# Optimization experiments

Hardware: AMD Instinct MI355X
Metric: run time of the kernel (lower is better)

Reference implementation:

```python
"""Hybrid gated-parallel decoder layer (Griffin-style merge of structurally different mixers).

Inputs:
  x   (BATCH, SEQ, D_MODEL) float32  residual stream
  mem (BATCH, MEM_LEN, D_MODEL) float32  fixed memory tokens
  plus per-layer parameters stacked on a leading DEPTH axis.
Output:
  (BATCH, SEQ, D_MODEL) float32 : final RMSNorm of the residual stream after DEPTH layers.

Each layer: h = RMSNorm(x); one combined input projection of h is partitioned into
  [pool input | pool SiLU gate | retention q | k | v | retention SiLU gate |
   memory query | memory SiLU gate | merge gate pool | merge gate ret | merge gate mem].
Branch A: causal multi-scale average pooling (windows 2/4/8/16 on four channel groups,
  cumulative-sum form, minus the token), per-group linear map, per-channel scale.
Branch B: multi-scale retention (per-head decay gamma_h = 1 - 2^(-5-h)), rotary on q/k,
  chunkwise-recurrent form, per-head RMS group norm.
Branch C: 4-head cross-attention into the memory tokens.
Each branch output is multiplied by SiLU(its gate path), projected to D_MODEL, the three
branches are merged with per-channel sigmoid gates, then one output projection and a residual add.
"""
import jax, jax.numpy as jnp
from jax import lax
import numpy as np

D_MODEL = 4096
BATCH = 1
SEQ = 8192
DEPTH = 1

MEM_LEN = 256

POOL_WINDOWS = (2, 4, 8, 16)
POOL_GROUPS = 4
POOL_WIDTH = D_MODEL
POOL_GROUP_DIM = POOL_WIDTH // POOL_GROUPS

RET_QK_DIM = 256
RET_HEADS = D_MODEL // RET_QK_DIM
RET_V_DIM = 2 * RET_QK_DIM
RET_QK_WIDTH = RET_HEADS * RET_QK_DIM
RET_V_WIDTH = RET_HEADS * RET_V_DIM
RET_CHUNK = 128

MEM_HEADS = 4
MEM_WIDTH = D_MODEL
MEM_HEAD_DIM = MEM_WIDTH // MEM_HEADS

ROPE_BASE = 10000.0
NORM_EPS = 1e-6

IN_SPLITS = (POOL_WIDTH, POOL_WIDTH,
             RET_QK_WIDTH, RET_QK_WIDTH, RET_V_WIDTH, RET_V_WIDTH,
             MEM_WIDTH, MEM_WIDTH,
             D_MODEL, D_MODEL, D_MODEL)
IN_WIDTH = sum(IN_SPLITS)
IN_OFFSETS = tuple(int(o) for o in np.cumsum(IN_SPLITS)[:-1])


def rmsnorm(x, g):
    xf = x.astype(jnp.float32)
    y = xf * lax.rsqrt(jnp.mean(xf * xf, axis=-1, keepdims=True) + NORM_EPS)
    return (y * g.astype(jnp.float32)).astype(x.dtype)


def causal_multiscale_pool(u, w_group, scale):
    """u: (B,S,POOL_WIDTH). Trailing-window means (clipped at sequence start) minus token,
    per-group linear map, per-channel scale."""
    B, S, W = u.shape
    uf = u.astype(jnp.float32)
    c = jnp.concatenate([jnp.zeros((B, 1, W), jnp.float32), jnp.cumsum(uf, axis=1)], axis=1)
    c = c.reshape(B, S + 1, POOL_GROUPS, POOL_GROUP_DIM)
    t = jnp.arange(S)
    pooled = []
    for gi, w in enumerate(POOL_WINDOWS):
        cg = c[:, :, gi]
        lo = cg[:, jnp.maximum(t + 1 - w, 0)]
        cnt = jnp.minimum(t + 1, w).astype(jnp.float32)
        pooled.append((cg[:, 1:] - lo) / cnt[None, :, None])
    pooled = jnp.stack(pooled, axis=2)
    mixed = pooled - uf.reshape(B, S, POOL_GROUPS, POOL_GROUP_DIM)
    y = jnp.einsum('bsgd,gde->bsge', mixed, w_group.astype(jnp.float32))
    y = y.reshape(B, S, W) * scale.astype(jnp.float32)
    return y.astype(u.dtype)


def rope(x, pos):
    """x: (B,S,H,d), rotary with half-split layout."""
    half = x.shape[-1] // 2
    inv = ROPE_BASE ** (-jnp.arange(half, dtype=jnp.float32) / half)
    ang = pos[:, None] * inv[None, :]
    cos = jnp.cos(ang)[None, :, None, :]
    sin = jnp.sin(ang)[None, :, None, :]
    xf = x.astype(jnp.float32)
    x1, x2 = xf[..., :half], xf[..., half:]
    return jnp.concatenate([x1 * cos - x2 * sin, x2 * cos + x1 * sin], axis=-1)


def chunkwise_retention(q, k, v):
    """q,k: (B,S,H,dk) float32; v: (B,S,H,dv). Returns (B,S,H,dv) float32.
    o_t = sum_{s<=t} gamma_h^(t-s) (q_t . k_s) v_s, computed chunk by chunk with a carried state."""
    B, S, H, dk = q.shape
    dv = v.shape[-1]
    C = RET_CHUNK
    N = S // C
    lg = jnp.log1p(-(2.0 ** (-5.0 - jnp.arange(H, dtype=jnp.float32))))
    idx = jnp.arange(C, dtype=jnp.float32)
    diff = idx[:, None] - idx[None, :]
    intra = jnp.where(diff >= 0, jnp.exp(jnp.maximum(diff, 0.0)[None] * lg[:, None, None]), 0.0)
    q_decay = jnp.exp((idx + 1.0)[None, :] * lg[:, None])
    k_decay = jnp.exp((C - 1.0 - idx)[None, :] * lg[:, None])
    chunk_decay = jnp.exp(C * lg)

    def to_chunks(a):
        d = a.shape[-1]
        return a.astype(jnp.float32).reshape(B, N, C, H, d).transpose(1, 0, 3, 2, 4)

    def step(state, xs):
        qc, kc, vc = xs
        scores = jnp.einsum('bhid,bhjd->bhij', qc, kc) * intra[None]
        inner = jnp.einsum('bhij,bhje->bhie', scores, vc)
        cross = jnp.einsum('bhid,bhde->bhie', qc * q_decay[None, :, :, None], state)
        new_state = state * chunk_decay[None, :, None, None] + jnp.einsum(
            'bhjd,bhje->bhde', kc * k_decay[None, :, :, None], vc)
        return new_state, inner + cross

    s0 = jnp.zeros((B, H, dk, dv), jnp.float32)
    _, o = lax.scan(step, s0, (to_chunks(q), to_chunks(k), to_chunks(v)))
    return o.transpose(1, 0, 3, 2, 4).reshape(B, S, H, dv)


def memory_cross_attention(qm, km, vm):
    """qm: (B,S,Hm,dm); km, vm: (B,M,Hm,dm)."""
    scores = jnp.einsum('bshd,bmhd->bhsm', qm.astype(jnp.float32), km.astype(jnp.float32))
    p = jax.nn.softmax(scores * (MEM_HEAD_DIM ** -0.5), axis=-1)
    return jnp.einsum('bhsm,bmhd->bshd', p.astype(vm.dtype), vm)


def setup_inputs(seed: int = 0) -> dict:
    key = jax.random.key(seed)
    ks = jax.random.split(key, 16)
    f32 = jnp.float32

    def nrm(k, shape, fan_in):
        return jax.random.normal(k, shape, f32) * (fan_in ** -0.5)

    return {
        "x": jax.random.normal(ks[0], (BATCH, SEQ, D_MODEL), f32),
        "mem": jax.random.normal(ks[1], (BATCH, MEM_LEN, D_MODEL), f32),
        "norm_in": 1.0 + 0.02 * jax.random.normal(ks[2], (DEPTH, D_MODEL), f32),
        "norm_mem": 1.0 + 0.02 * jax.random.normal(ks[3], (DEPTH, D_MODEL), f32),
        "w_in": nrm(ks[4], (DEPTH, D_MODEL, IN_WIDTH), D_MODEL),
        "w_pool_group": nrm(ks[5], (DEPTH, POOL_GROUPS, POOL_GROUP_DIM, POOL_GROUP_DIM), POOL_GROUP_DIM),
        "pool_scale": 1.0 + 0.02 * jax.random.normal(ks[6], (DEPTH, POOL_WIDTH), f32),
        "w_mem_k": nrm(ks[7], (DEPTH, D_MODEL, MEM_WIDTH), D_MODEL),
        "w_mem_v": nrm(ks[8], (DEPTH, D_MODEL, MEM_WIDTH), D_MODEL),
        "w_proj_pool": nrm(ks[9], (DEPTH, POOL_WIDTH, D_MODEL), POOL_WIDTH),
        "w_proj_ret": nrm(ks[10], (DEPTH, RET_V_WIDTH, D_MODEL), RET_V_WIDTH),
        "w_proj_mem": nrm(ks[11], (DEPTH, MEM_WIDTH, D_MODEL), MEM_WIDTH),
        "w_out": nrm(ks[12], (DEPTH, D_MODEL, D_MODEL), D_MODEL),
        "norm_f": 1.0 + 0.02 * jax.random.normal(ks[13], (D_MODEL,), f32),
    }


def reference(x, mem, norm_in, norm_mem, w_in, w_pool_group, pool_scale, w_mem_k, w_mem_v,
              w_proj_pool, w_proj_ret, w_proj_mem, w_out, norm_f):
    B, S, _ = x.shape
    M = mem.shape[1]
    pos = jnp.arange(S, dtype=jnp.float32)
    for l in range(DEPTH):
        h = rmsnorm(x, norm_in[l])
        z = h @ w_in[l]
        (u_pool, g_pool, q, k, v, g_ret, q_mem, g_mem,
         a_pool, a_ret, a_mem) = jnp.split(z, IN_OFFSETS, axis=-1)

        pool_out = causal_multiscale_pool(u_pool, w_pool_group[l], pool_scale[l]) * jax.nn.silu(g_pool)
        branch_pool = pool_out @ w_proj_pool[l]

        qh = rope(q.reshape(B, S, RET_HEADS, RET_QK_DIM), pos)
        kh = rope(k.reshape(B, S, RET_HEADS, RET_QK_DIM), pos) * (RET_QK_DIM ** -0.5)
        vh = v.reshape(B, S, RET_HEADS, RET_V_DIM)
        o = chunkwise_retention(qh, kh, vh)
        o = o * lax.rsqrt(jnp.mean(o * o, axis=-1, keepdims=True) + NORM_EPS)
        ret_out = o.reshape(B, S, RET_V_WIDTH).astype(x.dtype) * jax.nn.silu(g_ret)
        branch_ret = ret_out @ w_proj_ret[l]

        memn = rmsnorm(mem, norm_mem[l])
        km = (memn @ w_mem_k[l]).reshape(B, M, MEM_HEADS, MEM_HEAD_DIM)
        vm = (memn @ w_mem_v[l]).reshape(B, M, MEM_HEADS, MEM_HEAD_DIM)
        mo = memory_cross_attention(q_mem.reshape(B, S, MEM_HEADS, MEM_HEAD_DIM), km, vm)
        mem_out = mo.reshape(B, S, MEM_WIDTH) * jax.nn.silu(g_mem)
        branch_mem = mem_out @ w_proj_mem[l]

        merged = (jax.nn.sigmoid(a_pool) * branch_pool
                  + jax.nn.sigmoid(a_ret) * branch_ret
                  + jax.nn.sigmoid(a_mem) * branch_mem)
        x = x + merged @ w_out[l]
    return rmsnorm(x, norm_f)
```

## Files before the change

kernel.hip:

```cpp
#include <hip/hip_runtime.h>
#include <cstdio>
#include <cstdint>

#define LAS __attribute__((address_space(3)))
#define GAS __attribute__((address_space(1)))
typedef unsigned short bf16_t;
typedef short bf16x8 __attribute__((ext_vector_type(8)));
typedef float f32x4 __attribute__((ext_vector_type(4)));
typedef float f32x2 __attribute__((ext_vector_type(2)));
typedef unsigned u32x4 __attribute__((ext_vector_type(4)));
typedef unsigned u32x2 __attribute__((ext_vector_type(2)));

constexpr int SEQ = 8192, DM = 4096, MEML = 256, LDZ = 45056;
constexpr int NH = 16, DK = 256, DV = 512, CH = 256, NCH = SEQ / CH;
constexpr int ZO_U = 0, ZO_SGP = 4096, ZO_Q = 8192, ZO_K = 12288, ZO_SGR = 16384, ZO_QM = 24576, ZO_SGM = 28672, ZO_AP = 32768, ZO_AR = 36864, ZO_AM = 40960;
constexpr float NORM_EPS = 1e-6f;
constexpr int NWAVES = 8;

__device__ const float c_lg2g[16] = {
    -4.580368961e-02f, -2.272007650e-02f, -1.131531323e-02f, -5.646563141e-03f, -2.820519062e-03f, -1.409570255e-03f, -7.046129766e-04f, -3.522634716e-04f,
    -1.761209843e-04f, -8.805780458e-05f, -4.402823044e-05f, -2.201394726e-05f, -1.100693164e-05f, -5.503455325e-06f, -2.751725038e-06f, -1.375861863e-06f};
__device__ const float c_inv[128] = {
    1.000000000e+00f, 9.305720329e-01f, 8.659643531e-01f, 8.058421612e-01f, 7.498942018e-01f, 6.978305578e-01f, 6.493816376e-01f, 6.042963862e-01f, 5.623413324e-01f, 5.232990980e-01f, 4.869675338e-01f, 4.531583786e-01f, 4.216965139e-01f, 3.924189806e-01f, 3.651741147e-01f, 3.398208320e-01f,
    3.162277639e-01f, 2.942727208e-01f, 2.738419771e-01f, 2.548296750e-01f, 2.371373773e-01f, 2.206734121e-01f, 2.053525001e-01f, 1.910952926e-01f, 1.778279394e-01f, 1.654817164e-01f, 1.539926529e-01f, 1.433012635e-01f, 1.333521456e-01f, 1.240937784e-01f, 1.154781953e-01f, 1.074607819e-01f,
    1.000000015e-01f, 9.305720776e-02f, 8.659642935e-02f, 8.058422059e-02f, 7.498942316e-02f, 6.978306174e-02f, 6.493816525e-02f, 6.042964011e-02f, 5.623413250e-02f, 5.232991278e-02f, 4.869675264e-02f, 4.531583562e-02f, 4.216964915e-02f, 3.924189880e-02f, 3.651741147e-02f, 3.398208320e-02f,
    3.162277490e-02f, 2.942727134e-02f, 2.738419548e-02f, 2.548296750e-02f, 2.371373773e-02f, 2.206734009e-02f, 2.053525113e-02f, 1.910953037e-02f, 1.778279431e-02f, 1.654817164e-02f, 1.539926510e-02f, 1.433012541e-02f, 1.333521400e-02f, 1.240937784e-02f, 1.154781971e-02f, 1.074607857e-02f,
    9.999999776e-03f, 9.305720218e-03f, 8.659643121e-03f, 8.058422245e-03f, 7.498942316e-03f, 6.978305988e-03f, 6.493816152e-03f, 6.042963825e-03f, 5.623413250e-03f, 5.232991185e-03f, 4.869675264e-03f, 4.531583749e-03f, 4.216964822e-03f, 3.924189601e-03f, 3.651741194e-03f, 3.398208413e-03f,
    3.162277630e-03f, 2.942727180e-03f, 2.738419687e-03f, 2.548296703e-03f, 2.371373819e-03f, 2.206734149e-03f, 2.053525066e-03f, 1.910952968e-03f, 1.778279431e-03f, 1.654817141e-03f, 1.539926510e-03f, 1.433012541e-03f, 1.333521446e-03f, 1.240937738e-03f, 1.154782018e-03f, 1.074607833e-03f,
    1.000000047e-03f, 9.305720450e-04f, 8.659643354e-04f, 8.058421663e-04f, 7.498941850e-04f, 6.978305755e-04f, 6.493816036e-04f, 6.042963942e-04f, 5.623413017e-04f, 5.232990952e-04f, 4.869675322e-04f, 4.531583691e-04f, 4.216965172e-04f, 3.924189659e-04f, 3.651741135e-04f, 3.398208355e-04f,
    3.162277571e-04f, 2.942727297e-04f, 2.738419571e-04f, 2.548296761e-04f, 2.371373703e-04f, 2.206734061e-04f, 2.053525095e-04f, 1.910952997e-04f, 1.778279402e-04f, 1.654817170e-04f, 1.539926598e-04f, 1.433012512e-04f, 1.333521504e-04f, 1.240937709e-04f, 1.154782003e-04f, 1.074607862e-04f};

constexpr size_t MiB = 1u << 20;
constexpr size_t WS_CTL = 0, CTL_ZERO_BYTES = 4 * MiB;
constexpr int CW_BAR = 4096;
constexpr size_t CTL_RS = 1 * MiB;
constexpr size_t CTL_RSM = 1 * MiB + 512 * 1024;
constexpr size_t CTL_RSO = 1 * MiB + 768 * 1024;
constexpr size_t WS_WTA = CTL_ZERO_BYTES;
constexpr size_t WS_WTV = WS_WTA + (size_t)LDZ * DM * 2;
constexpr size_t WS_WG = WS_WTV + (size_t)8192 * DM * 2;
constexpr size_t WS_WK = WS_WG + (size_t)4 * 1024 * 1024 * 2;
constexpr size_t WS_WV = WS_WK + (size_t)DM * DM * 2;
constexpr size_t WS_WPP = WS_WV + (size_t)DM * DM * 2;
constexpr size_t WS_WPR = WS_WPP + (size_t)DM * DM * 2;
constexpr size_t WS_WPM = WS_WPR + (size_t)DM * 8192 * 2;
constexpr size_t WS_WO = WS_WPM + (size_t)DM * DM * 2;
constexpr size_t WS_H = WS_WO + (size_t)DM * DM * 2;
constexpr size_t WS_MEMN = WS_H + (size_t)SEQ * DM * 2;
constexpr size_t WS_ROPE = WS_MEMN + (size_t)MEML * DM * 2;
constexpr size_t WS_Z = WS_ROPE + (size_t)2 * SEQ * 128 * 4;
constexpr size_t WS_VS = WS_Z + (size_t)SEQ * LDZ * 2;
constexpr size_t WS_PQ = WS_VS + (size_t)NH * NCH * 512 * 512 * 2;
constexpr size_t WS_KDT = WS_PQ + (size_t)NH * SEQ * 512 * 2;
constexpr size_t WS_KVT = WS_KDT + (size_t)NH * NCH * 256 * 256 * 2;
constexpr size_t WS_O = WS_KVT + (size_t)NH * NCH * 512 * 256 * 2;
constexpr size_t WS_RETOUT = WS_O + (size_t)SEQ * 8192 * 2;
constexpr size_t WS_MIXED = WS_RETOUT + (size_t)SEQ * 8192 * 2;
constexpr size_t WS_POOLOUT = WS_MIXED + (size_t)SEQ * DM * 2;
constexpr size_t WS_MEMOUT = WS_POOLOUT + (size_t)SEQ * DM * 2;
constexpr size_t WS_KM = WS_MEMOUT + (size_t)SEQ * DM * 2;
constexpr size_t WS_VMT = WS_KM + (size_t)MEML * DM * 2;
constexpr size_t WS_PM = WS_VMT + (size_t)MEML * DM * 2;
constexpr size_t WS_MG = WS_PM + (size_t)4 * SEQ * 256 * 2;
constexpr size_t WS_MERGED = WS_MG + (size_t)SEQ * DM * 4;
constexpr size_t WS_END = WS_MERGED + (size_t)SEQ * DM * 2;

constexpr int RING_BYTES = 131072;
constexpr int LDSCTL_OFF = RING_BYTES, MISC_OFF = LDSCTL_OFF + 320;
constexpr int LDS_BYTES = 147456;

__device__ __forceinline__ unsigned cvt_pk_bf16(float lo, float hi) { unsigned r; asm volatile("v_cvt_pk_bf16_f32 %0, %1, %2" : "=v"(r) : "v"(lo), "v"(hi)); return r; }
__device__ __forceinline__ float bf_lo(unsigned w) { return __uint_as_float(w << 16); }
__device__ __forceinline__ float bf_hi(unsigned w) { return __uint_as_float(w & 0xffff0000u); }
__device__ __forceinline__ f32x4 bf4_lo(u32x4 g) { return (f32x4){bf_lo(g.x), bf_hi(g.x), bf_lo(g.y), bf_hi(g.y)}; }
__device__ __forceinline__ f32x4 bf4_hi(u32x4 g) { return (f32x4){bf_lo(g.z), bf_hi(g.z), bf_lo(g.w), bf_hi(g.w)}; }
__device__ __forceinline__ u32x4 pack8(f32x4 a, f32x4 b) { u32x4 w; w.x = cvt_pk_bf16(a[0], a[1]); w.y = cvt_pk_bf16(a[2], a[3]); w.z = cvt_pk_bf16(b[0], b[1]); w.w = cvt_pk_bf16(b[2], b[3]); return w; }
__device__ __forceinline__ float sigm(float x) { return __builtin_amdgcn_rcpf(1.0f + __builtin_amdgcn_exp2f(-1.44269504f * x)); }
__device__ __forceinline__ void atomic_addf(float* p, float v) { (void)__hip_atomic_fetch_add(p, v, __ATOMIC_RELAXED, __HIP_MEMORY_SCOPE_AGENT); }
__device__ __forceinline__ int lane_id() { int l = (int)__builtin_amdgcn_mbcnt_hi(~0u, __builtin_amdgcn_mbcnt_lo(~0u, 0u)); asm volatile("" : "+v"(l)); return l; }
__device__ __forceinline__ float wave_sum(float v) {
#pragma unroll
    for (int o = 1; o < 64; o <<= 1) v += __shfl_xor(v, o);
    return v;
}

namespace pg8 {
constexpr int BM = 256, BK = 64, HALF = 128, HTB = HALF * BK * 2, STAGE_BYTES = 8 * HTB, NXCD = 8, WGM = 8;
__host__ __device__ __forceinline__ int lds_byte(int r, int c) { const int st = (r >> 4) * 2 + (c >> 5), rr = r & 15, cc = c & 31, ob = rr * 64 + cc * 2; return st * 1024 + (ob ^ (((ob >> 9) & 1) << 5)); }
__host__ __device__ __forceinline__ void stage_rc(int b, int& R, int& C) { const int st = b / 1024, sb = b % 1024, swz = sb ^ (((sb >> 9) & 1) << 5); R = (st >> 1) * 16 + swz / 64; C = (st & 1) * 32 + (swz % 64) / 2; }
__host__ __device__ __forceinline__ int perm32(int rho) { const int n = rho >> 4, i = rho & 15; return 8 * (i >> 2) + 4 * n + (i & 3); }

struct Unit { int pm, pn, b; };

struct StaticOrder {
    int nM, nN, nwg, G, c;
    __device__ void init(int nM_, int nN_, int G_, int c_) { nM = nM_; nN = nN_; nwg = nM * nN; G = G_; c = c_; }
    __device__ bool next(int i, Unit& u) const {
        const long L = (long)i * G + c; if (L >= nwg) return false;
        int wgid = (int)L; { const int q = nwg / NXCD, r = nwg % NXCD, xcd = wgid % NXCD, off = wgid / NXCD; wgid = (xcd < r ? xcd * (q + 1) : r * (q + 1) + (xcd - r) * q) + off; }
        const int nig = WGM * nN, gid = wgid / nig, fm = gid * WGM, gsz = (nM - fm) < WGM ? (nM - fm) : WGM;
        u.pm = fm + ((wgid % nig) % gsz); u.pn = (wgid % nig) / gsz; u.b = 0; return true;
    }
    __device__ __forceinline__ void a_ready(const Unit&) const {}
    __device__ __forceinline__ void done(const Unit&) const {}
};
struct BatchOrder {
    int nM, nN, total, G, c;
    __device__ void init(int nb, int nM_, int nN_, int G_, int c_) { nM = nM_; nN = nN_; total = nb * nM * nN; G = G_; c = c_; }
    __device__ bool next(int i, Unit& u) const {
        const int L = i * G + c; if (L >= total) return false;
        u.pn = L % nN; const int t = L / nN; u.pm = t % nM; u.b = t / nM; return true;
    }
    __device__ __forceinline__ void a_ready(const Unit&) const {}
    __device__ __forceinline__ void done(const Unit&) const {}
};
template <int LDA, int LDB, int NT, int A_PM, int A_PN, int A_B, int B_PM, int B_PN, int B_B>
struct Prob {
    const bf16_t* A; const bf16_t* B;
    static constexpr int lda = LDA, ldb = LDB, nt = NT;
    __device__ __forceinline__ const char* a_base(const Unit& u) const { return (const char*)(A + (u.pm * A_PM + u.pn * A_PN + u.b * A_B)); }
    __device__ __forceinline__ const char* b_base(const Unit& u) const { return (const char*)(B + (u.pm * B_PM + u.pn * B_PN + u.b * B_B)); }
};

template <class ProbT, class Epi, class Sched, bool ALIGN_EPI = true>
__device__ __forceinline__ void gemm_phase(LAS unsigned char* lds, const int wid, const ProbT P, const Sched& S, const Epi& E) {
    const int lane = lane_id(), tid = wid * 64 + lane, wr = wid >> 2, wc = wid & 3, fr = lane & 15, fq = lane >> 4;
    constexpr int nt = ProbT::nt;
    unsigned voffA[2], voffB[2];
#pragma unroll
    for (int i = 0; i < 2; ++i) { int R, C; stage_rc(tid * 16 + i * 8192, R, C); const int Rb = Epi::PERM ? ((R & ~31) + perm32(R & 31)) : R;
        voffA[i] = (unsigned)(R * ProbT::lda + C) * 2u; voffB[i] = (unsigned)(Rb * ProbT::ldb + C) * 2u; }
    const size_t kstep = (size_t)(BK * 2);
    constexpr size_t hstepA = (size_t)HALF * ProbT::lda * 2, hstepB = (size_t)HALF * ProbT::ldb * 2;
    const unsigned ldsw = (unsigned)wid * 1024u;
    const int aoff = lds_byte(wr * 64 + fr, fq * 8), boff = lds_byte(wc * 32 + fr, fq * 8);
#define PG8_SA(b, h) (((b) * 2 + (h)) * HTB)
#define PG8_SB(b, h) ((4 + (b) * 2 + (h)) * HTB)
#define PG8_STAGE(bufoff, gbase, voff) do { _Pragma("unroll") for (int _i = 0; _i < 2; ++_i) \
        __builtin_amdgcn_global_load_lds((const unsigned*)((const char*)(gbase) + (voff)[_i]), (LAS unsigned*)(lds + (bufoff) + ldsw + _i * 8192), 16, 0, 0); } while (0)
#define PG8_LDA(dst, b, h) do { _Pragma("unroll") for (int m = 0; m < 4; ++m) _Pragma("unroll") for (int k = 0; k < 2; ++k) dst[m][k] = *(const LAS bf16x8*)(lds + PG8_SA(b, h) + aoff + m * 2048 + k * 1024); } while (0)
#define PG8_LDB(dst, b, h) do { _Pragma("unroll") for (int n = 0; n < 2; ++n) _Pragma("unroll") for (int k = 0; k < 2; ++k) dst[n][k] = *(const LAS bf16x8*)(lds + PG8_SB(b, h) + boff + n * 2048 + k * 1024); } while (0)
#define PG8_MMA(ai, bj, At, Bt) do { __builtin_amdgcn_s_setprio(1); _Pragma("unroll") for (int m = 0; m < 4; ++m) _Pragma("unroll") for (int n = 0; n < 2; ++n) _Pragma("unroll") for (int k = 0; k < 2; ++k) \
        acc[ai][bj][m][n] = __builtin_amdgcn_mfma_f32_16x16x32_bf16(Bt[n][k], At[m][k], acc[ai][bj][m][n], 0, 0, 0); __builtin_amdgcn_s_setprio(0); } while (0)
#define PG8_WAIT_V(n) asm volatile("s_waitcnt vmcnt(" #n ")" ::: "memory")
#define PG8_WAIT_L(n) asm volatile("s_waitcnt lgkmcnt(" #n ")" ::: "memory")
#define PG8_BAR __builtin_amdgcn_s_barrier()
#define PG8_SCHED __builtin_amdgcn_sched_barrier(0)
    Unit cur, nxt; int ui = 0;
    if (!S.next(0, cur)) return;
    f32x4 acc[2][2][4][2];
#pragma unroll
    for (int a = 0; a < 2; ++a)
#pragma unroll
        for (int b = 0; b < 2; ++b)
#pragma unroll
            for (int m = 0; m < 4; ++m)
#pragma unroll
                for (int n = 0; n < 2; ++n) acc[a][b][m][n] = (f32x4){0.f, 0.f, 0.f, 0.f};
    bf16x8 At[4][2], B0[2][2], B1[2][2];
    const char* cA = P.a_base(cur); const char* cB = P.b_base(cur);
    S.a_ready(cur);
    PG8_STAGE(PG8_SB(0, 0), cB, voffB); PG8_STAGE(PG8_SB(0, 1), cB + hstepB, voffB); PG8_STAGE(PG8_SA(0, 0), cA, voffA); PG8_STAGE(PG8_SA(0, 1), cA + hstepA, voffA);
    if (wr == 1) PG8_BAR;
    PG8_WAIT_V(2); PG8_BAR;
    PG8_STAGE(PG8_SB(1, 0), cB + kstep, voffB); PG8_STAGE(PG8_SA(1, 0), cA + kstep, voffA); PG8_STAGE(PG8_SB(1, 1), cB + hstepB + kstep, voffB);
    PG8_WAIT_V(6); PG8_BAR;
    for (;;) {
        const bool has_next = S.next(ui + 1, nxt);
        const char* nA = has_next ? P.a_base(nxt) : cA; const char* nB = has_next ? P.b_base(nxt) : cB;
        for (int t = 0; t < nt; t += 2) {
            const bool last = (t == nt - 2);
            const char* a1 = cA + (size_t)(t + 1) * kstep;
            const char* a2 = last ? nA : cA + (size_t)(t + 2) * kstep; const char* b2 = last ? nB : cB + (size_t)(t + 2) * kstep;
            const char* a3 = a2 + kstep; const char* b3 = b2 + kstep;
            if (last && has_next) S.a_ready(nxt);
            PG8_LDB(B0, 0, 0); PG8_LDB(B1, 0, 1); PG8_SCHED; PG8_LDA(At, 0, 0); PG8_STAGE(PG8_SA(1, 1), a1 + hstepA, voffA);
            PG8_WAIT_V(8); PG8_WAIT_L(0); PG8_BAR; PG8_MMA(0, 0, At, B0); PG8_MMA(0, 1, At, B1); PG8_BAR; PG8_SCHED;
            PG8_LDA(At, 0, 1); PG8_STAGE(PG8_SB(0, 0), b2, voffB); PG8_STAGE(PG8_SB(0, 1), b2 + hstepB, voffB); PG8_STAGE(PG8_SA(0, 0), a2, voffA);
            PG8_WAIT_V(8); PG8_WAIT_L(0); PG8_BAR; PG8_MMA(1, 0, At, B0); PG8_MMA(1, 1, At, B1); PG8_BAR; PG8_SCHED;
            PG8_LDB(B0, 1, 0); PG8_LDB(B1, 1, 1); PG8_SCHED; PG8_LDA(At, 1, 0); PG8_STAGE(PG8_SA(0, 1), a2 + hstepA, voffA);
            PG8_WAIT_V(8); PG8_WAIT_L(0); PG8_BAR; PG8_MMA(0, 0, At, B0); PG8_MMA(0, 1, At, B1); PG8_BAR; PG8_SCHED;
            PG8_LDA(At, 1, 1); PG8_STAGE(PG8_SB(1, 0), b3, voffB); PG8_STAGE(PG8_SB(1, 1), b3 + hstepB, voffB); PG8_STAGE(PG8_SA(1, 0), a3, voffA);
            PG8_WAIT_V(8); PG8_WAIT_L(0); PG8_BAR; PG8_MMA(1, 0, At, B0); PG8_MMA(1, 1, At, B1); PG8_BAR; PG8_SCHED;
        }
        if constexpr (ALIGN_EPI) { if (wr == 0) PG8_BAR; }
        E(acc, cur, wr, wc); S.done(cur);
        if (!has_next) break;
#pragma unroll
        for (int a = 0; a < 2; ++a)
#pragma unroll
            for (int b = 0; b < 2; ++b)
#pragma unroll
                for (int m = 0; m < 4; ++m)
#pragma unroll
                    for (int n = 0; n < 2; ++n) acc[a][b][m][n] = (f32x4){0.f, 0.f, 0.f, 0.f};
        cur = nxt; cA = nA; cB = nB; ++ui;
        if constexpr (ALIGN_EPI) { if (wr == 1) PG8_BAR; }
    }
    PG8_WAIT_V(0);
    if constexpr (!ALIGN_EPI) { if (wr == 0) PG8_BAR; }
    PG8_BAR;
#undef PG8_SA
#undef PG8_SB
#undef PG8_STAGE
#undef PG8_LDA
#undef PG8_LDB
#undef PG8_MMA
#undef PG8_WAIT_V
#undef PG8_WAIT_L
#undef PG8_BAR
#undef PG8_SCHED
}

typedef const f32x4 (&AccRef)[2][2][4][2];
#define ROWG(ai, m) ({ int _r = (ai) * 128 + (m) * 16; asm volatile("" : "+v"(_r)); _r; })

struct EpiPlain {
    static constexpr bool PERM = true;
    bf16_t* O; int ldc, sb, spm, spn;
    __device__ __forceinline__ void operator()(AccRef acc, const Unit& u, int wr, int wc) const {
        const int lane_ = lane_id(), fr = lane_ & 15, fq = lane_ >> 4;
        bf16_t* base = O + (u.b * sb + u.pm * spm + u.pn * spn) + (wr * 64 + fr) * ldc + wc * 32 + fq * 8;
#pragma unroll
        for (int ai = 0; ai < 2; ++ai)
#pragma unroll
            for (int m = 0; m < 4; ++m)
#pragma unroll
                for (int bj = 0; bj < 2; ++bj) *(u32x4*)(base + (size_t)(ai * 128 + m * 16) * ldc + bj * 128) = pack8(acc[ai][bj][m][0], acc[ai][bj][m][1]);
    }
};

struct EpiMain {
    static constexpr bool PERM = true;
    bf16_t* Z; bf16_t* PQ; bf16_t* KdT; const float* ropec; const float* ropes;
    __device__ __forceinline__ void operator()(AccRef acc, const Unit& u, int wr, int wc) const {
        const int lane_ = lane_id(), fr = lane_ & 15, fq = lane_ >> 4;
        const int pn = u.pn, lr0 = wr * 64 + fr, lc = wc * 32 + fq * 8;
        bf16_t* zb = Z + (size_t)(u.pm * 256 + lr0) * LDZ + pn * 256 + lc;
        if (pn >= 32 && pn < 64) {
            const bool isk = pn >= 48; const int head = (pn - 32) & 15; const float lg = c_lg2g[head];
#pragma unroll
            for (int ai = 0; ai < 2; ++ai)
#pragma unroll
                for (int m = 0; m < 4; ++m) {
                    const int rg = ROWG(ai, m), il = lr0 + rg, row = u.pm * 256 + il;
                    const f32x4 c0 = *(const f32x4*)(ropec + (size_t)row * 128 + lc), c1 = *(const f32x4*)(ropec + (size_t)row * 128 + lc + 4);
                    const f32x4 s0 = *(const f32x4*)(ropes + (size_t)row * 128 + lc), s1 = *(const f32x4*)(ropes + (size_t)row * 128 + lc + 4);
                    const f32x4 x10 = acc[ai][0][m][0], x11 = acc[ai][0][m][1], x20 = acc[ai][1][m][0], x21 = acc[ai][1][m][1];
                    const f32x4 y10 = x10 * c0 - x20 * s0, y11 = x11 * c1 - x21 * s1, y20 = x20 * c0 + x10 * s0, y21 = x21 * c1 + x11 * s1;
                    bf16_t* zr = zb + (size_t)rg * LDZ;
                    *(u32x4*)zr = pack8(y10, y11); *(u32x4*)(zr + 128) = pack8(y20, y21);
                    if (!isk) {
                        const float dq = __builtin_amdgcn_exp2f((float)(il + 1) * lg);
                        bf16_t* pq = PQ + ((size_t)head * SEQ + row) * 512 + 256 + lc;
                        *(u32x4*)pq = pack8(y10 * dq, y11 * dq); *(u32x4*)(pq + 128) = pack8(y20 * dq, y21 * dq);
                    } else {
                        const float dk = __builtin_amdgcn_exp2f((float)(255 - il) * lg);
                        bf16_t* kt = KdT + ((size_t)(head * NCH + u.pm) * 256 + lc) * 256 + il;
                        const u32x4 w1 = pack8(y10 * dk, y11 * dk), w2 = pack8(y20 * dk, y21 * dk);
                        kt[0 * 256] = (bf16_t)(w1.x & 0xffffu); kt[1 * 256] = (bf16_t)(w1.x >> 16); kt[2 * 256] = (bf16_t)(w1.y & 0xffffu); kt[3 * 256] = (bf16_t)(w1.y >> 16);
                        kt[4 * 256] = (bf16_t)(w1.z & 0xffffu); kt[5 * 256] = (bf16_t)(w1.z >> 16); kt[6 * 256] = (bf16_t)(w1.w & 0xffffu); kt[7 * 256] = (bf16_t)(w1.w >> 16);
                        bf16_t* kt2 = kt + 128 * 256;
                        kt2[0 * 256] = (bf16_t)(w2.x & 0xffffu); kt2[1 * 256] = (bf16_t)(w2.x >> 16); kt2[2 * 256] = (bf16_t)(w2.y & 0xffffu); kt2[3 * 256] = (bf16_t)(w2.y >> 16);
                        kt2[4 * 256] = (bf16_t)(w2.z & 0xffffu); kt2[5 * 256] = (bf16_t)(w2.z >> 16); kt2[6 * 256] = (bf16_t)(w2.w & 0xffffu); kt2[7 * 256] = (bf16_t)(w2.w >> 16);
                    }
                    asm volatile("" ::: "memory");
                }
        } else {
            const int act = (pn < 16) ? 0 : (pn < 96) ? 1 : (pn < 112) ? 0 : (pn < 128) ? 1 : 2;
#pragma unroll
            for (int ai = 0; ai < 2; ++ai)
#pragma unroll
                for (int m = 0; m < 4; ++m) { const int rg = ROWG(ai, m);
#pragma unroll
                    for (int bj = 0; bj < 2; ++bj) {
                        f32x4 v0 = acc[ai][bj][m][0], v1 = acc[ai][bj][m][1];
#pragma unroll
                        for (int e = 0; e < 4; ++e) { const float s0 = sigm(v0[e]), s1 = sigm(v1[e]);
                            v0[e] = act == 0 ? v0[e] : (act == 1 ? v0[e] * s0 : s0); v1[e] = act == 0 ? v1[e] : (act == 1 ? v1[e] * s1 : s1); }
                        *(u32x4*)(zb + (size_t)rg * LDZ + bj * 128) = pack8(v0, v1);
                    }
                    asm volatile("" ::: "memory"); }
        }
    }
};

struct EpiVt {
    static constexpr bool PERM = true;
    bf16_t* VS;
    __device__ __forceinline__ void operator()(AccRef acc, const Unit& u, int wr, int wc) const {
        const int lane_ = lane_id(), fr = lane_ & 15, fq = lane_ >> 4;
        bf16_t* base = VS + ((size_t)((u.pm >> 1) * NCH + u.pn) * 512 + (u.pm & 1) * 256 + wr * 64 + fr) * 512 + wc * 32 + fq * 8;
#pragma unroll
        for (int ai = 0; ai < 2; ++ai)
#pragma unroll
            for (int m = 0; m < 4; ++m)
#pragma unroll
                for (int bj = 0; bj < 2; ++bj) *(u32x4*)(base + (size_t)(ai * 128 + m * 16) * 512 + bj * 128) = pack8(acc[ai][bj][m][0], acc[ai][bj][m][1]);
    }
};

struct EpiScores {
    static constexpr bool PERM = true;
    bf16_t* PQ;
    __device__ __forceinline__ void operator()(AccRef acc, const Unit& u, int wr, int wc) const {
        const int lane_ = lane_id(), fr = lane_ & 15, fq = lane_ >> 4;
        const float lg = c_lg2g[u.b]; const int lr0 = wr * 64 + fr, lc = wc * 32 + fq * 8;
        bf16_t* base = PQ + ((size_t)u.b * SEQ + u.pm * 256 + lr0) * 512 + lc;
        float gp[8];
#pragma unroll
        for (int e = 0; e < 8; ++e) gp[e] = __builtin_amdgcn_exp2f((float)(7 - e) * lg);
#pragma unroll
        for (int ai = 0; ai < 2; ++ai)
#pragma unroll
            for (int m = 0; m < 4; ++m) { const int rg = ROWG(ai, m);
#pragma unroll
                for (int bj = 0; bj < 2; ++bj) {
                    const int dd = (lr0 + rg) - (lc + bj * 128);
                    const float g0 = __builtin_amdgcn_exp2f((float)(dd - 7) * lg);
                    f32x4 v0 = acc[ai][bj][m][0], v1 = acc[ai][bj][m][1];
#pragma unroll
                    for (int e = 0; e < 4; ++e) { v0[e] = (dd - e) >= 0 ? v0[e] * (g0 * gp[e]) : 0.f; v1[e] = (dd - 4 - e) >= 0 ? v1[e] * (g0 * gp[4 + e]) : 0.f; }
                    *(u32x4*)(base + (size_t)rg * 512 + bj * 128) = pack8(v0, v1);
                }
                asm volatile("" ::: "memory");
            }
    }
};

struct EpiRetOut {
    static constexpr bool PERM = true;
    bf16_t* O; float* RS;
    __device__ __forceinline__ void operator()(AccRef acc, const Unit& u, int wr, int wc) const {
        const int lane_ = lane_id(), fr = lane_ & 15, fq = lane_ >> 4;
        const int row0 = u.pm * 256 + wr * 64 + fr;
        bf16_t* base = O + (size_t)row0 * 8192 + u.b * 512 + u.pn * 256 + wc * 32 + fq * 8;
#pragma unroll
        for (int ai = 0; ai < 2; ++ai)
#pragma unroll
            for (int m = 0; m < 4; ++m) { const int rg = ROWG(ai, m);
                float s = 0.f;
#pragma unroll
                for (int bj = 0; bj < 2; ++bj) { const f32x4 v0 = acc[ai][bj][m][0], v1 = acc[ai][bj][m][1];
                    s += (v0[0] * v0[0] + v0[1] * v0[1]) + (v0[2] * v0[2] + v0[3] * v0[3]) + (v1[0] * v1[0] + v1[1] * v1[1]) + (v1[2] * v1[2] + v1[3] * v1[3]);
                    *(u32x4*)(base + (size_t)rg * 8192 + bj * 128) = pack8(v0, v1); }
                s += __shfl_xor(s, 16); s += __shfl_xor(s, 32);
                if (fq == 0) atomic_addf(RS + (size_t)u.b * SEQ + row0 + rg, s);
                asm volatile("" ::: "memory");
            }
    }
};

struct EpiMemS {
    static constexpr bool PERM = true;
    bf16_t* Pm; float* RSm;
    __device__ __forceinline__ void operator()(AccRef acc, const Unit& u, int wr, int wc) const {
        const int lane_ = lane_id(), fr = lane_ & 15, fq = lane_ >> 4;
        const int row0 = u.pm * 256 + wr * 64 + fr;
        bf16_t* base = Pm + ((size_t)u.b * SEQ + row0) * 256 + wc * 32 + fq * 8;
#pragma unroll
        for (int ai = 0; ai < 2; ++ai)
#pragma unroll
            for (int m = 0; m < 4; ++m) { const int rg = ROWG(ai, m);
                float s = 0.f;
#pragma unroll
                for (int bj = 0; bj < 2; ++bj) { f32x4 v0 = acc[ai][bj][m][0], v1 = acc[ai][bj][m][1];
#pragma unroll
                    for (int e = 0; e < 4; ++e) { v0[e] = __builtin_amdgcn_exp2f(fminf(v0[e], 80.f) * 1.44269504f); v1[e] = __builtin_amdgcn_exp2f(fminf(v1[e], 80.f) * 1.44269504f); }
                    const u32x4 w = pack8(v0, v1);
                    s += (bf_lo(w.x) + bf_hi(w.x)) + (bf_lo(w.y) + bf_hi(w.y)) + (bf_lo(w.z) + bf_hi(w.z)) + (bf_lo(w.w) + bf_hi(w.w));
                    *(u32x4*)(base + (size_t)rg * 256 + bj * 128) = w; }
                s += __shfl_xor(s, 16); s += __shfl_xor(s, 32);
                if (fq == 0) atomic_addf(RSm + (size_t)u.b * SEQ + row0 + rg, s);
                asm volatile("" ::: "memory");
            }
    }
};

struct EpiMemPV {
    static constexpr bool PERM = true;
    const float* RSm; const bf16_t* Zg; bf16_t* Out;
    __device__ __forceinline__ void operator()(AccRef acc, const Unit& u, int wr, int wc) const {
        const int lane_ = lane_id(), fr = lane_ & 15, fq = lane_ >> 4;
        const int row0 = u.pm * 256 + wr * 64 + fr, col0 = u.b * 1024 + u.pn * 256 + wc * 32 + fq * 8;
#pragma unroll
        for (int ai = 0; ai < 2; ++ai)
#pragma unroll
            for (int m = 0; m < 4; ++m) { const int row = row0 + ROWG(ai, m);
                const float rinv = 1.0f / RSm[(size_t)u.b * SEQ + row];
#pragma unroll
                for (int bj = 0; bj < 2; ++bj) { const u32x4 g = *(const u32x4*)(Zg + (size_t)row * LDZ + col0 + bj * 128);
                    *(u32x4*)(Out + (size_t)row * DM + col0 + bj * 128) = pack8(acc[ai][bj][m][0] * rinv * bf4_lo(g), acc[ai][bj][m][1] * rinv * bf4_hi(g)); }
                asm volatile("" ::: "memory"); }
    }
};

struct EpiPool {
    static constexpr bool PERM = true;
    const float* scale; const bf16_t* Zg; bf16_t* Out;
    __device__ __forceinline__ void operator()(AccRef acc, const Unit& u, int wr, int wc) const {
        const int lane_ = lane_id(), fr = lane_ & 15, fq = lane_ >> 4;
        const int row0 = u.pm * 256 + wr * 64 + fr, col0 = u.b * 1024 + u.pn * 256 + wc * 32 + fq * 8;
        f32x4 sc[2][2];
#pragma unroll
        for (int bj = 0; bj < 2; ++bj) { sc[bj][0] = *(const f32x4*)(scale + col0 + bj * 128); sc[bj][1] = *(const f32x4*)(scale + col0 + bj * 128 + 4); }
#pragma unroll
        for (int ai = 0; ai < 2; ++ai)
#pragma unroll
            for (int m = 0; m < 4; ++m) { const int row = row0 + ROWG(ai, m);
#pragma unroll
                for (int bj = 0; bj < 2; ++bj) { const u32x4 g = *(const u32x4*)(Zg + (size_t)row * LDZ + col0 + bj * 128);
                    *(u32x4*)(Out + (size_t)row * DM + col0 + bj * 128) = pack8(acc[ai][bj][m][0] * sc[bj][0] * bf4_lo(g), acc[ai][bj][m][1] * sc[bj][1] * bf4_hi(g)); }
                asm volatile("" ::: "memory"); }
    }
};

template <int STAGE> struct EpiProj {
    static constexpr bool PERM = true;
    const bf16_t* Zg; float* Mg; bf16_t* Merged;
    __device__ __forceinline__ void operator()(AccRef acc, const Unit& u, int wr, int wc) const {
        const int lane_ = lane_id(), fr = lane_ & 15, fq = lane_ >> 4;
        const int row0 = u.pm * 256 + wr * 64 + fr, col0 = u.pn * 256 + wc * 32 + fq * 8;
#pragma unroll
        for (int ai = 0; ai < 2; ++ai)
#pragma unroll
            for (int m = 0; m < 4; ++m) { const int row = row0 + ROWG(ai, m);
#pragma unroll
                for (int bj = 0; bj < 2; ++bj) { const u32x4 g = *(const u32x4*)(Zg + (size_t)row * LDZ + col0 + bj * 128);
                    f32x4 v0 = acc[ai][bj][m][0] * bf4_lo(g), v1 = acc[ai][bj][m][1] * bf4_hi(g);
                    float* mp = Mg + (size_t)row * DM + col0 + bj * 128;
                    if (STAGE > 0) { v0 += *(const f32x4*)mp; v1 += *(const f32x4*)(mp + 4); }
                    if (STAGE < 2) { *(f32x4*)mp = v0; *(f32x4*)(mp + 4) = v1; }
                    else *(u32x4*)(Merged + (size_t)row * DM + col0 + bj * 128) = pack8(v0, v1); }
                asm volatile("" ::: "memory"); }
    }
};

struct EpiOutProj {
    static constexpr bool PERM = false;
    const float* x; float* out; float* RSo;
    __device__ __forceinline__ void operator()(AccRef acc, const Unit& u, int wr, int wc) const {
        const int lane_ = lane_id(), fr = lane_ & 15, fq = lane_ >> 4;
        const int row0 = u.pm * 256 + wr * 64 + fr, col0 = u.pn * 256 + wc * 32 + fq * 4;
#pragma unroll
        for (int ai = 0; ai < 2; ++ai)
#pragma unroll
            for (int m = 0; m < 4; ++m) { const int row = row0 + ROWG(ai, m); float s = 0.f;
#pragma unroll
                for (int bj = 0; bj < 2; ++bj)
#pragma unroll
                    for (int n = 0; n < 2; ++n) { const size_t off = (size_t)row * DM + col0 + bj * 128 + n * 16;
                        const f32x4 v = *(const f32x4*)(x + off) + acc[ai][bj][m][n]; *(f32x4*)(out + off) = v;
                        s += (v[0] * v[0] + v[1] * v[1]) + (v[2] * v[2] + v[3] * v[3]); }
                s += __shfl_xor(s, 16); s += __shfl_xor(s, 32);
                if (fq == 0) atomic_addf(RSo + row, s);
                asm volatile("" ::: "memory"); }
    }
};
}

#define XB_TMO      128
#define XB_XCNT(j)  (256  + 64 * (j))
#define XB_XSUB(j)  (1280 + 64 * (j))
#define XB_XGEN(j)  (2304 + 64 * (j))
#define XB_TOP      3328
#define XB_TOPGEN   3392
#define XCD_BAR_WORDS 3456
#define XB_SPIN_CAP (1u << 18)
__device__ __forceinline__ unsigned xb_ld(unsigned* p)              { return __hip_atomic_load(p, __ATOMIC_RELAXED, __HIP_MEMORY_SCOPE_AGENT); }
__device__ __forceinline__ unsigned xb_add(unsigned* p, unsigned v) { return __hip_atomic_fetch_add(p, v, __ATOMIC_RELAXED, __HIP_MEMORY_SCOPE_AGENT); }
__device__ __forceinline__ unsigned xb_xcc_id() { return (unsigned)__builtin_amdgcn_s_getreg((3 << 11) | 20) & 0xFu; }
#define XB_SPIN(cond, bar) do { unsigned _sp = 0; while (cond) { __builtin_amdgcn_s_sleep(1); \
    if ((++_sp & 255u) == 0u) { if (xb_ld(&(bar)[XB_TMO])) break; if (_sp > XB_SPIN_CAP) { atomicAdd(&(bar)[XB_TMO], 1u); break; } } } } while (0)
struct XcdBarrier { unsigned* bar; unsigned x; volatile LAS unsigned* st; };
__device__ __forceinline__ XcdBarrier xcd_barrier_post(unsigned* bar, volatile LAS unsigned* st, bool leader) {
    XcdBarrier b; b.bar = bar; b.x = xb_xcc_id(); b.st = st;
    if (leader) (void)xb_add(&bar[XB_XCNT(b.x)], 1u);
    return b;
}
__device__ __forceinline__ void xcd_barrier_complete(unsigned* bar, unsigned x, unsigned& nloc, unsigned& nx) {
    const unsigned G = gridDim.x * gridDim.y * gridDim.z;
    unsigned sum, cnt, mine, sp = 0u;
    for (;;) {
        sum = 0u; cnt = 0u; mine = 0u;
#pragma unroll
        for (unsigned j = 0; j < 16; ++j) { const unsigned c = xb_ld(&bar[XB_XCNT(j)]); sum += c; cnt += (c > 0u) ? 1u : 0u; mine = (j == x) ? c : mine; }
        if (sum == G) break;
        __builtin_amdgcn_s_sleep(1);
        if ((++sp & 255u) == 0u) { if (xb_ld(&bar[XB_TMO])) break; if (sp > XB_SPIN_CAP) { atomicAdd(&bar[XB_TMO], 1u); break; } }
    }
    nloc = mine > 0u ? mine : 1u; nx = cnt > 0u ? cnt : 1u;
}
__device__ __forceinline__ void xcd_barrier(const XcdBarrier& b, bool leader) {
    asm volatile("s_waitcnt vmcnt(0)" ::: "memory");
    __syncthreads();
    if (leader) {
        unsigned* bar = b.bar;
        __builtin_amdgcn_s_waitcnt(0);
        unsigned nloc = b.st[0], nx = b.st[1];
        if (nloc == 0u) { xcd_barrier_complete(bar, b.x, nloc, nx); b.st[0] = nloc; b.st[1] = nx; }
        const unsigned old = xb_add(&bar[XB_XSUB(b.x)], 1u);
        const unsigned gen = old / nloc;
        if (old + 1u == (gen + 1u) * nloc) {
            __builtin_amdgcn_fence(__ATOMIC_RELEASE, "agent");
            asm volatile("s_waitcnt vmcnt(0)" ::: "memory");
            const unsigned og = xb_add(&bar[XB_TOP], 1u);
            const unsigned tg = og / nx;
            if (og + 1u == (tg + 1u) * nx) xb_add(&bar[XB_TOPGEN], 1u);
            else XB_SPIN(xb_ld(&bar[XB_TOPGEN]) == tg, bar);
            __builtin_amdgcn_fence(__ATOMIC_ACQUIRE, "agent");
            xb_add(&bar[XB_XGEN(b.x)], 1u);
            asm volatile("s_waitcnt vmcnt(0)" ::: "memory");
        } else {
            XB_SPIN(xb_ld(&bar[XB_XGEN(b.x)]) == gen, bar);
            __builtin_amdgcn_fence(__ATOMIC_ACQUIRE, "agent");
            asm volatile("s_waitcnt vmcnt(0)" ::: "memory");
        }
    }
    __syncthreads();
}

#define LDS_WAIT() asm volatile("s_waitcnt lgkmcnt(0)" ::: "memory")
__device__ __forceinline__ void transpose_item(const float* W, int ldw, int col0, int k0, bf16_t* WT, int ldt, int row0, float scale, LAS float* scr, int lane) {
#pragma unroll 8
    for (int i = 0; i < 32; ++i) { const int kk = 2 * i + (lane >> 5); scr[kk * 33 + (lane & 31)] = W[(size_t)(k0 + kk) * ldw + col0 + (lane & 31)]; }
    LDS_WAIT(); asm volatile("" ::: "memory");
    const int c = lane & 7;
#pragma unroll
    for (int j = 0; j < 4; ++j) { const int n = (lane >> 3) + 8 * j; const LAS float* s = scr + (8 * c) * 33 + n;
        u32x4 o; o.x = cvt_pk_bf16(s[0 * 33] * scale, s[1 * 33] * scale); o.y = cvt_pk_bf16(s[2 * 33] * scale, s[3 * 33] * scale); o.z = cvt_pk_bf16(s[4 * 33] * scale, s[5 * 33] * scale); o.w = cvt_pk_bf16(s[6 * 33] * scale, s[7 * 33] * scale);
        *(u32x4*)(WT + (size_t)(row0 + n) * ldt + k0 + 8 * c) = o; }
    LDS_WAIT(); asm volatile("" ::: "memory");
}
__device__ __forceinline__ void transpose_job(const float* W, int K, int ldw, int coff, int ncols, bf16_t* WT, int roff, float scale, LAS float* scr, int lane, int gw, int ngw) {
    const int nblk = ncols / 32, items = (K / 64) * nblk;
    for (int it = gw; it < items; it += ngw) { const int kb = it / nblk, nb = it % nblk;
        transpose_item(W, ldw, coff + 32 * nb, 64 * kb, WT, K, roff + 32 * nb, scale, scr, lane); }
}
__device__ __forceinline__ void rms_row_to_bf16(const float* xrow, const float* g, bf16_t* orow, int lane) {
    const f32x4* xr = (const f32x4*)xrow + lane; const f32x4* gr = (const f32x4*)g + lane;
    f32x4 v[16]; float s = 0.f;
#pragma unroll
    for (int j = 0; j < 16; ++j) { v[j] = xr[64 * j]; s += (v[j][0] * v[j][0] + v[j][1] * v[j][1]) + (v[j][2] * v[j][2] + v[j][3] * v[j][3]); }
    const float rstd = 1.0f / sqrtf(wave_sum(s) * (1.0f / DM) + NORM_EPS);
    u32x2* o8 = (u32x2*)orow + lane;
#pragma unroll
    for (int j = 0; j < 16; ++j) { const f32x4 gg = gr[64 * j]; u32x2 w; w.x = cvt_pk_bf16(v[j][0] * rstd * gg[0], v[j][1] * rstd * gg[1]); w.y = cvt_pk_bf16(v[j][2] * rstd * gg[2], v[j][3] * rstd * gg[3]); o8[64 * j] = w; }
}

struct Args { const float* in[14]; float* out; unsigned char* ws; };
#define WSP(type, off) ((type*)(ws + (off)))
__global__ void __launch_bounds__(NWAVES * 64, 2) fwd(Args args) {
    extern __shared__ __attribute__((aligned(16))) unsigned char lds_raw[];
    LAS unsigned char* lds = (LAS unsigned char*)lds_raw;
    const int G = gridDim.x, bx = blockIdx.x;
    unsigned char* const ws = args.ws;
    unsigned* const ctl = (unsigned*)(ws + WS_CTL);
    using pg8::Prob; using pg8::gemm_phase;

    const int wave = __builtin_amdgcn_readfirstlane((int)threadIdx.x >> 6);
    for (int u = threadIdx.x; u < (LDS_BYTES - LDSCTL_OFF) / 4; u += NWAVES * 64) ((LAS unsigned*)(lds + LDSCTL_OFF))[u] = 0u;
    __syncthreads();
    (void)xcd_barrier_post(ctl + CW_BAR, (volatile LAS unsigned*)(lds + MISC_OFF) + 8, wave == 0 && lane_id() == 0);
#define GRID_BAR() do { XcdBarrier _b; _b.bar = (unsigned*)(args.ws + WS_CTL) + CW_BAR; _b.x = xb_xcc_id(); _b.st = (volatile LAS unsigned*)(lds + MISC_OFF) + 8; xcd_barrier(_b, wave == 0 && lane_id() == 0); } while (0)
#define TIDS() const int lane = lane_id(), tid = wave * 64 + lane; \
    const int gw = bx * NWAVES + wave, ngw = G * NWAVES; const size_t gt = (size_t)bx * (NWAVES * 64) + tid, ngt = (size_t)G * (NWAVES * 64); (void)lane; (void)gw; (void)ngw; (void)gt; (void)ngt

    {
        TIDS();
        const float* w_in = args.in[4];
        LAS float* scr = (LAS float*)(lds + wave * 16384);
        bf16_t* WtA = WSP(bf16_t, WS_WTA);
        transpose_job(w_in, DM, 53248, 0, 12288, WtA, 0, 1.0f, scr, lane, gw, ngw);
        transpose_job(w_in, DM, 53248, 12288, 4096, WtA, 12288, 0.0625f, scr, lane, gw, ngw);
        transpose_job(w_in, DM, 53248, 16384, 8192, WSP(bf16_t, WS_WTV), 0, 1.0f, scr, lane, gw, ngw);
        transpose_job(w_in, DM, 53248, 24576, 8192, WtA, 16384, 1.0f, scr, lane, gw, ngw);
        transpose_job(w_in, DM, 53248, 32768, 4096, WtA, 24576, 0.03125f, scr, lane, gw, ngw);
        transpose_job(w_in, DM, 53248, 36864, 16384, WtA, 28672, 1.0f, scr, lane, gw, ngw);
#pragma unroll 1
        for (int g = 0; g < 4; ++g) transpose_job(args.in[5] + (size_t)g * 1024 * 1024, 1024, 1024, 0, 1024, WSP(bf16_t, WS_WG) + (size_t)g * 1024 * 1024, 0, 1.0f, scr, lane, gw, ngw);
        transpose_job(args.in[7], DM, DM, 0, DM, WSP(bf16_t, WS_WK), 0, 1.0f, scr, lane, gw, ngw);
        transpose_job(args.in[8], DM, DM, 0, DM, WSP(bf16_t, WS_WV), 0, 1.0f, scr, lane, gw, ngw);
        transpose_job(args.in[9], DM, DM, 0, DM, WSP(bf16_t, WS_WPP), 0, 1.0f, scr, lane, gw, ngw);
        transpose_job(args.in[10], 8192, DM, 0, DM, WSP(bf16_t, WS_WPR), 0, 1.0f, scr, lane, gw, ngw);
        transpose_job(args.in[11], DM, DM, 0, DM, WSP(bf16_t, WS_WPM), 0, 1.0f, scr, lane, gw, ngw);
        transpose_job(args.in[12], DM, DM, 0, DM, WSP(bf16_t, WS_WO), 0, 1.0f, scr, lane, gw, ngw);
        for (int m = gw; m < SEQ + MEML; m += ngw) {
            if (m < SEQ) rms_row_to_bf16(args.in[0] + (size_t)m * DM, args.in[2], WSP(bf16_t, WS_H) + (size_t)m * DM, lane);
            else rms_row_to_bf16(args.in[1] + (size_t)(m - SEQ) * DM, args.in[3], WSP(bf16_t, WS_MEMN) + (size_t)(m - SEQ) * DM, lane);
        }
        float* ropec = WSP(float, WS_ROPE); float* ropes = ropec + (size_t)SEQ * 128;
        for (size_t i = gt; i < (size_t)SEQ * 128; i += ngt) {
            const int pos = (int)(i >> 7), fi = (int)(i & 127);
            const float ang = (float)pos * c_inv[fi];
            const double rev = (double)ang * 0.15915494309189533577; const float fr_ = (float)(rev - __builtin_rint(rev));
            ropec[i] = __builtin_amdgcn_cosf(fr_); ropes[i] = __builtin_amdgcn_sinf(fr_);
        }
    }
    GRID_BAR();

    {
        { Prob<DM, DM, DM / 64, 0, 0, 0, 0, 256 * DM, 0> p{WSP(bf16_t, WS_MEMN), WSP(bf16_t, WS_WK)}; pg8::BatchOrder S; S.init(1, 1, 16, G, bx);
          pg8::EpiPlain E{WSP(bf16_t, WS_KM), DM, 0, 0, 256}; gemm_phase(lds, wave, p, S, E); }
        { Prob<DM, DM, DM / 64, 256 * DM, 0, 0, 0, 0, 0> p{WSP(bf16_t, WS_WV), WSP(bf16_t, WS_MEMN)}; pg8::BatchOrder S; S.init(1, 16, 1, G, (bx + G - 16) % G);
          pg8::EpiPlain E{WSP(bf16_t, WS_VMT), 256, 0, 256 * 256, 0}; gemm_phase(lds, wave, p, S, E); }
        { Prob<DM, DM, DM / 64, 256 * DM, 0, 0, 0, 256 * DM, 0> p{WSP(bf16_t, WS_H), WSP(bf16_t, WS_WTA)}; pg8::StaticOrder S; S.init(SEQ / 256, LDZ / 256, G, bx);
          pg8::EpiMain E{WSP(bf16_t, WS_Z), WSP(bf16_t, WS_PQ), WSP(bf16_t, WS_KDT), WSP(float, WS_ROPE), WSP(float, WS_ROPE) + (size_t)SEQ * 128}; gemm_phase(lds, wave, p, S, E); }
        { Prob<DM, DM, DM / 64, 256 * DM, 0, 0, 0, 256 * DM, 0> p{WSP(bf16_t, WS_WTV), WSP(bf16_t, WS_H)}; pg8::StaticOrder S; S.init(8192 / 256, SEQ / 256, G, bx);
          pg8::EpiVt E{WSP(bf16_t, WS_VS)}; gemm_phase(lds, wave, p, S, E); }
    }
    GRID_BAR();

    {
        {
            TIDS();
            const bf16_t* Z = WSP(bf16_t, WS_Z); bf16_t* Mixed = WSP(bf16_t, WS_MIXED);
            for (size_t i = gt; i < (size_t)SEQ * 512; i += ngt) {
                const int c8 = (int)(i & 511), t = (int)(i >> 9), w = 2 << (c8 >> 7);
                const int lo = (t - w + 1) > 0 ? (t - w + 1) : 0;
                const bf16_t* up = Z + ZO_U + c8 * 8;
                f32x4 s0 = (f32x4){0.f, 0.f, 0.f, 0.f}, s1 = s0;
                for (int s = lo; s < t; ++s) { const u32x4 v = *(const u32x4*)(up + (size_t)s * LDZ); s0 += bf4_lo(v); s1 += bf4_hi(v); }
                const u32x4 vt = *(const u32x4*)(up + (size_t)t * LDZ); const f32x4 u0 = bf4_lo(vt), u1 = bf4_hi(vt);
                const float rc = 1.0f / (float)(t - lo + 1);
                *(u32x4*)(Mixed + (size_t)t * DM + c8 * 8) = pack8((s0 + u0) * rc - u0, (s1 + u1) * rc - u1);
            }
        }
        { Prob<512, 256, 4, 512 * 512, 256 * 512, NCH * 512 * 512, 256 * 256, 0, NCH * 256 * 256> p{WSP(bf16_t, WS_VS), WSP(bf16_t, WS_KDT)}; pg8::BatchOrder S; S.init(NH, NCH, 2, G, bx);
          pg8::EpiPlain E{WSP(bf16_t, WS_KVT), 256, NCH * 512 * 256, 512 * 256, 256 * 256}; gemm_phase(lds, wave, p, S, E); }
        { Prob<LDZ, LDZ, 4, 256 * LDZ, 0, 256, 256 * LDZ, 0, 256> p{WSP(bf16_t, WS_Z) + ZO_Q, WSP(bf16_t, WS_Z) + ZO_K}; pg8::BatchOrder S; S.init(NH, NCH, 1, G, bx);
          pg8::EpiScores E{WSP(bf16_t, WS_PQ)}; gemm_phase(lds, wave, p, S, E); }
        { Prob<LDZ, DM, 16, 256 * LDZ, 0, 1024, 0, 0, 1024> p{WSP(bf16_t, WS_Z) + ZO_QM, WSP(bf16_t, WS_KM)}; pg8::BatchOrder S; S.init(4, SEQ / 256, 1, G, bx);
          pg8::EpiMemS E{WSP(bf16_t, WS_PM), WSP(float, CTL_RSM)}; gemm_phase(lds, wave, p, S, E); }
    }
    GRID_BAR();

    {
        {
            TIDS();
            for (size_t i = gt; i < (size_t)NH * 512 * 32; i += ngt) {
                const int d8 = (int)(i & 31), e = (int)((i >> 5) & 511), h = (int)(i >> 14);
                const float gc = __builtin_amdgcn_exp2f(256.0f * c_lg2g[h]);
                f32x4 s0 = (f32x4){0.f, 0.f, 0.f, 0.f}, s1 = s0;
                const bf16_t* kv = WSP(bf16_t, WS_KVT) + ((size_t)(h * NCH) * 512 + e) * 256 + d8 * 8;
                bf16_t* st = WSP(bf16_t, WS_VS) + ((size_t)(h * NCH) * 512 + e) * 512 + 256 + d8 * 8;
#pragma unroll 4
                for (int n = 0; n < NCH; ++n) {
                    *(u32x4*)(st + (size_t)n * 512 * 512) = pack8(s0, s1);
                    const u32x4 v = *(const u32x4*)(kv + (size_t)n * 512 * 256);
                    s0 = s0 * gc + bf4_lo(v); s1 = s1 * gc + bf4_hi(v);
                }
            }
        }
        { Prob<DM, 1024, 16, 256 * DM, 0, 1024, 0, 256 * 1024, 1024 * 1024> p{WSP(bf16_t, WS_MIXED), WSP(bf16_t, WS_WG)}; pg8::BatchOrder S; S.init(4, SEQ / 256, 4, G, bx);
          pg8::EpiPool E{args.in[6], WSP(bf16_t, WS_Z) + ZO_SGP, WSP(bf16_t, WS_POOLOUT)}; gemm_phase(lds, wave, p, S, E); }
        { Prob<256, 256, 4, 256 * 256, 0, SEQ * 256, 0, 256 * 256, 1024 * 256> p{WSP(bf16_t, WS_PM), WSP(bf16_t, WS_VMT)}; pg8::BatchOrder S; S.init(4, SEQ / 256, 4, G, bx);
          pg8::EpiMemPV E{WSP(float, CTL_RSM), WSP(bf16_t, WS_Z) + ZO_SGM, WSP(bf16_t, WS_MEMOUT)}; gemm_phase(lds, wave, p, S, E); }
    }
    GRID_BAR();

    {
        Prob<512, 512, 8, 256 * 512, 0, SEQ * 512, 512 * 512, 256 * 512, NCH * 512 * 512> p{WSP(bf16_t, WS_PQ), WSP(bf16_t, WS_VS)}; pg8::BatchOrder S; S.init(NH, NCH, 2, G, bx);
        pg8::EpiRetOut E{WSP(bf16_t, WS_O), WSP(float, CTL_RS)}; gemm_phase(lds, wave, p, S, E);
    }
    GRID_BAR();

    {
        TIDS();
        const float* RS = WSP(float, CTL_RS); const bf16_t* Ob = WSP(bf16_t, WS_O); const bf16_t* Z = WSP(bf16_t, WS_Z); bf16_t* RetOut = WSP(bf16_t, WS_RETOUT);
        for (size_t i = gt; i < (size_t)SEQ * 1024; i += ngt) {
            const int c8 = (int)(i & 1023), t = (int)(i >> 10), h = c8 >> 6;
            const float rstd = 1.0f / sqrtf(RS[(size_t)h * SEQ + t] * (1.0f / DV) + NORM_EPS);
            const u32x4 o = *(const u32x4*)(Ob + (size_t)t * 8192 + c8 * 8), g = *(const u32x4*)(Z + (size_t)t * LDZ + ZO_SGR + c8 * 8);
            *(u32x4*)(RetOut + (size_t)t * 8192 + c8 * 8) = pack8(bf4_lo(o) * rstd * bf4_lo(g), bf4_hi(o) * rstd * bf4_hi(g));
        }
    }
    GRID_BAR();

    {
        { Prob<DM, DM, DM / 64, 256 * DM, 0, 0, 0, 256 * DM, 0> p{WSP(bf16_t, WS_POOLOUT), WSP(bf16_t, WS_WPP)}; pg8::StaticOrder S; S.init(SEQ / 256, DM / 256, G, bx);
          pg8::EpiProj<0> E{WSP(bf16_t, WS_Z) + ZO_AP, WSP(float, WS_MG), WSP(bf16_t, WS_MERGED)}; gemm_phase(lds, wave, p, S, E); }
        { Prob<8192, 8192, 8192 / 64, 256 * 8192, 0, 0, 0, 256 * 8192, 0> p{WSP(bf16_t, WS_RETOUT), WSP(bf16_t, WS_WPR)}; pg8::StaticOrder S; S.init(SEQ / 256, DM / 256, G, bx);
          pg8::EpiProj<1> E{WSP(bf16_t, WS_Z) + ZO_AR, WSP(float, WS_MG), WSP(bf16_t, WS_MERGED)}; gemm_phase(lds, wave, p, S, E); }
        { Prob<DM, DM, DM / 64, 256 * DM, 0, 0, 0, 256 * DM, 0> p{WSP(bf16_t, WS_MEMOUT), WSP(bf16_t, WS_WPM)}; pg8::StaticOrder S; S.init(SEQ / 256, DM / 256, G, bx);
          pg8::EpiProj<2> E{WSP(bf16_t, WS_Z) + ZO_AM, WSP(float, WS_MG), WSP(bf16_t, WS_MERGED)}; gemm_phase(lds, wave, p, S, E); }
    }
    GRID_BAR();

    {
        Prob<DM, DM, DM / 64, 256 * DM, 0, 0, 0, 256 * DM, 0> p{WSP(bf16_t, WS_MERGED), WSP(bf16_t, WS_WO)}; pg8::StaticOrder S; S.init(SEQ / 256, DM / 256, G, bx);
        pg8::EpiOutProj E{args.in[0], args.out, WSP(float, CTL_RSO)}; gemm_phase(lds, wave, p, S, E);
    }
    GRID_BAR();

    {
        TIDS();
        const bool bad = xb_ld(ctl + CW_BAR + XB_TMO) != 0u;
        const float* RSo = WSP(float, CTL_RSO); const float* norm_f = args.in[13]; float* out = args.out;
        for (size_t i = gt; i < (size_t)SEQ * 1024; i += ngt) {
            const int c4 = (int)(i & 1023), t = (int)(i >> 10);
            const float rstd = 1.0f / sqrtf(RSo[t] * (1.0f / DM) + NORM_EPS);
            f32x4 v = *(const f32x4*)(out + (size_t)t * DM + c4 * 4) * rstd * *(const f32x4*)(norm_f + c4 * 4);
            if (bad) v = (f32x4){__builtin_nanf(""), __builtin_nanf(""), __builtin_nanf(""), __builtin_nanf("")};
            *(f32x4*)(out + (size_t)t * DM + c4 * 4) = v;
        }
    }
}

extern "C" void kernel_launch(void* const* d_in, const int* in_sizes, int n_in, void* d_out, int out_size, void* d_ws, size_t ws_size, hipStream_t stream) {
    static int grid = 0;
    if (grid == 0) {
        if (n_in != 14 || out_size != SEQ * DM || ws_size < WS_END) { fprintf(stderr, "kernel_launch: unexpected shapes (n_in %d, out %d, ws %zu < %zu); nothing launched\n", n_in, out_size, ws_size, (size_t)WS_END); grid = -1; return; }
        int dev = 0, cus = 0, per_cu = 0;
        if (hipGetDevice(&dev) != hipSuccess || hipDeviceGetAttribute(&cus, hipDeviceAttributeMultiprocessorCount, dev) != hipSuccess) { grid = -1; return; }
        if (hipFuncSetAttribute((const void*)fwd, hipFuncAttributeMaxDynamicSharedMemorySize, LDS_BYTES) != hipSuccess) { fprintf(stderr, "kernel_launch: hipFuncSetAttribute failed\n"); grid = -1; return; }
        if (hipOccupancyMaxActiveBlocksPerMultiprocessor(&per_cu, (const void*)fwd, NWAVES * 64, LDS_BYTES) != hipSuccess || per_cu < 1) fprintf(stderr, "kernel_launch: occupancy query reports %d\n", per_cu);
        (void)hipGetLastError();
        grid = cus;
    }
    if (grid < 0) return;
    (void)in_sizes;
    if (hipMemsetAsync((char*)d_ws + WS_CTL, 0, CTL_ZERO_BYTES, stream) != hipSuccess) return;
    Args a{};
    for (int i = 0; i < 14; ++i) a.in[i] = (const float*)d_in[i];
    a.out = (float*)d_out; a.ws = (unsigned char*)d_ws;
    hipLaunchKernelGGL(fwd, dim3(grid), dim3(NWAVES * 64), LDS_BYTES, stream, a);
}
```

Baseline: 5.215 ms.

## Retune GEMM pipeline, widen transposes, batch elementwise loads, and rebalance phase grouping

New measurement: 5.060 ms. -3.0%, faster.

```diff
diff --git a/kernel.hip b/kernel.hip
--- a/kernel.hip
+++ b/kernel.hip
@@ -1,6 +1,12 @@
 #include <hip/hip_runtime.h>
 #include <cstdio>
 #include <cstdint>
+#ifndef BIG_ALIGN
+#define BIG_ALIGN true
+#endif
+#ifndef BIG_SP2
+#define BIG_SP2 true
+#endif
 
 #define LAS __attribute__((address_space(3)))
 #define GAS __attribute__((address_space(1)))
@@ -63,10 +69,14 @@
 constexpr size_t WS_PM = WS_VMT + (size_t)MEML * DM * 2;
 constexpr size_t WS_MG = WS_PM + (size_t)4 * SEQ * 256 * 2;
 constexpr size_t WS_MERGED = WS_MG + (size_t)SEQ * DM * 4;
-constexpr size_t WS_END = WS_MERGED + (size_t)SEQ * DM * 2;
+constexpr size_t WS_KMP = WS_MERGED + (size_t)SEQ * DM * 2;
+constexpr size_t WS_VMTP = WS_KMP + (size_t)8 * MEML * DM * 4;
+constexpr size_t WS_END = WS_VMTP + (size_t)8 * MEML * DM * 4;
 
 constexpr int RING_BYTES = 131072;
-constexpr int LDSCTL_OFF = RING_BYTES, MISC_OFF = LDSCTL_OFF + 320;
+constexpr int TR_TILE_BYTES = 64 * 65 * 4;
+constexpr int LDSCTL_OFF = 8 * TR_TILE_BYTES, MISC_OFF = LDSCTL_OFF + 320;
+static_assert(LDSCTL_OFF >= RING_BYTES, "LDS map");
 constexpr int LDS_BYTES = 147456;
 
 __device__ __forceinline__ unsigned cvt_pk_bf16(float lo, float hi) { unsigned r; asm volatile("v_cvt_pk_bf16_f32 %0, %1, %2" : "=v"(r) : "v"(lo), "v"(hi)); return r; }
@@ -78,9 +88,10 @@
 __device__ __forceinline__ float sigm(float x) { return __builtin_amdgcn_rcpf(1.0f + __builtin_amdgcn_exp2f(-1.44269504f * x)); }
 __device__ __forceinline__ void atomic_addf(float* p, float v) { (void)__hip_atomic_fetch_add(p, v, __ATOMIC_RELAXED, __HIP_MEMORY_SCOPE_AGENT); }
 __device__ __forceinline__ int lane_id() { int l = (int)__builtin_amdgcn_mbcnt_hi(~0u, __builtin_amdgcn_mbcnt_lo(~0u, 0u)); asm volatile("" : "+v"(l)); return l; }
-__device__ __forceinline__ float wave_sum(float v) {
-#pragma unroll
-    for (int o = 1; o < 64; o <<= 1) v += __shfl_xor(v, o);
+__device__ __forceinline__ float shx(float v, int lane, int mask) { return __int_as_float(__builtin_amdgcn_ds_bpermute((lane ^ mask) << 2, __float_as_int(v))); }
+__device__ __forceinline__ float wave_sum(float v, int lane) {
+#pragma unroll
+    for (int o = 1; o < 64; o <<= 1) v += shx(v, lane, o);
     return v;
 }
 
@@ -122,7 +133,7 @@
     __device__ __forceinline__ const char* b_base(const Unit& u) const { return (const char*)(B + (u.pm * B_PM + u.pn * B_PN + u.b * B_B)); }
 };
 
-template <class ProbT, class Epi, class Sched, bool ALIGN_EPI = true>
+template <bool ALIGN_EPI = true, bool SP2 = true, class ProbT, class Epi, class Sched>
 __device__ __forceinline__ void gemm_phase(LAS unsigned char* lds, const int wid, const ProbT P, const Sched& S, const Epi& E) {
     const int lane = lane_id(), tid = wid * 64 + lane, wr = wid >> 2, wc = wid & 3, fr = lane & 15, fq = lane >> 4;
     constexpr int nt = ProbT::nt;
@@ -160,11 +171,19 @@
     bf16x8 At[4][2], B0[2][2], B1[2][2];
     const char* cA = P.a_base(cur); const char* cB = P.b_base(cur);
     S.a_ready(cur);
+    if constexpr (SP2) {
     PG8_STAGE(PG8_SB(0, 0), cB, voffB); PG8_STAGE(PG8_SB(0, 1), cB + hstepB, voffB); PG8_STAGE(PG8_SA(0, 0), cA, voffA); PG8_STAGE(PG8_SA(0, 1), cA + hstepA, voffA);
     if (wr == 1) PG8_BAR;
     PG8_WAIT_V(2); PG8_BAR;
     PG8_STAGE(PG8_SB(1, 0), cB + kstep, voffB); PG8_STAGE(PG8_SA(1, 0), cA + kstep, voffA); PG8_STAGE(PG8_SB(1, 1), cB + hstepB + kstep, voffB);
     PG8_WAIT_V(6); PG8_BAR;
+    } else {
+    PG8_STAGE(PG8_SB(0, 0), cB, voffB); PG8_STAGE(PG8_SA(0, 0), cA, voffA); PG8_STAGE(PG8_SB(0, 1), cB + hstepB, voffB); PG8_STAGE(PG8_SA(0, 1), cA + hstepA, voffA);
+    if (wr == 1) PG8_BAR;
+    PG8_WAIT_V(4); PG8_BAR;
+    PG8_STAGE(PG8_SB(1, 0), cB + kstep, voffB); PG8_STAGE(PG8_SA(1, 0), cA + kstep, voffA); PG8_STAGE(PG8_SB(1, 1), cB + hstepB + kstep, voffB);
+    PG8_WAIT_V(6); PG8_BAR;
+    }
     for (;;) {
         const bool has_next = S.next(ui + 1, nxt);
         const char* nA = has_next ? P.a_base(nxt) : cA; const char* nB = has_next ? P.b_base(nxt) : cB;
@@ -174,6 +193,7 @@
             const char* a2 = last ? nA : cA + (size_t)(t + 2) * kstep; const char* b2 = last ? nB : cB + (size_t)(t + 2) * kstep;
             const char* a3 = a2 + kstep; const char* b3 = b2 + kstep;
             if (last && has_next) S.a_ready(nxt);
+            if constexpr (SP2) {
             PG8_LDB(B0, 0, 0); PG8_LDB(B1, 0, 1); PG8_SCHED; PG8_LDA(At, 0, 0); PG8_STAGE(PG8_SA(1, 1), a1 + hstepA, voffA);
             PG8_WAIT_V(8); PG8_WAIT_L(0); PG8_BAR; PG8_MMA(0, 0, At, B0); PG8_MMA(0, 1, At, B1); PG8_BAR; PG8_SCHED;
             PG8_LDA(At, 0, 1); PG8_STAGE(PG8_SB(0, 0), b2, voffB); PG8_STAGE(PG8_SB(0, 1), b2 + hstepB, voffB); PG8_STAGE(PG8_SA(0, 0), a2, voffA);
@@ -182,6 +202,24 @@
             PG8_WAIT_V(8); PG8_WAIT_L(0); PG8_BAR; PG8_MMA(0, 0, At, B0); PG8_MMA(0, 1, At, B1); PG8_BAR; PG8_SCHED;
             PG8_LDA(At, 1, 1); PG8_STAGE(PG8_SB(1, 0), b3, voffB); PG8_STAGE(PG8_SB(1, 1), b3 + hstepB, voffB); PG8_STAGE(PG8_SA(1, 0), a3, voffA);
             PG8_WAIT_V(8); PG8_WAIT_L(0); PG8_BAR; PG8_MMA(1, 0, At, B0); PG8_MMA(1, 1, At, B1); PG8_BAR; PG8_SCHED;
+            } else {
+            PG8_LDB(B0, 0, 0); PG8_SCHED; PG8_LDA(At, 0, 0); PG8_STAGE(PG8_SA(1, 1), a1 + hstepA, voffA);
+            PG8_WAIT_L(8); PG8_BAR; PG8_WAIT_L(0); PG8_MMA(0, 0, At, B0); PG8_BAR; PG8_SCHED;
+            PG8_LDB(B1, 0, 1); PG8_STAGE(PG8_SB(0, 0), b2, voffB);
+            PG8_BAR; PG8_WAIT_L(0); PG8_MMA(0, 1, At, B1); PG8_BAR;
+            PG8_LDA(At, 0, 1); PG8_STAGE(PG8_SA(0, 0), a2, voffA);
+            PG8_BAR; PG8_WAIT_L(0); PG8_MMA(1, 0, At, B0); PG8_BAR; PG8_SCHED;
+            PG8_STAGE(PG8_SB(0, 1), b2 + hstepB, voffB);
+            PG8_WAIT_V(6); PG8_BAR; PG8_MMA(1, 1, At, B1); PG8_BAR;
+            PG8_LDB(B0, 1, 0); PG8_SCHED; PG8_LDA(At, 1, 0); PG8_STAGE(PG8_SA(0, 1), a2 + hstepA, voffA);
+            PG8_WAIT_L(8); PG8_BAR; PG8_WAIT_L(0); PG8_MMA(0, 0, At, B0); PG8_BAR; PG8_SCHED;
+            PG8_LDB(B1, 1, 1); PG8_STAGE(PG8_SB(1, 0), b3, voffB);
+            PG8_BAR; PG8_WAIT_L(0); PG8_MMA(0, 1, At, B1); PG8_BAR;
+            PG8_LDA(At, 1, 1); PG8_STAGE(PG8_SA(1, 0), a3, voffA);
+            PG8_BAR; PG8_WAIT_L(0); PG8_MMA(1, 0, At, B0); PG8_BAR; PG8_SCHED;
+            PG8_STAGE(PG8_SB(1, 1), b3 + hstepB, voffB);
+            PG8_WAIT_V(6); PG8_BAR; PG8_MMA(1, 1, At, B1); PG8_BAR;
+            }
         }
         if constexpr (ALIGN_EPI) { if (wr == 0) PG8_BAR; }
         E(acc, cur, wr, wc); S.done(cur);
@@ -227,6 +265,23 @@
             for (int m = 0; m < 4; ++m)
 #pragma unroll
                 for (int bj = 0; bj < 2; ++bj) *(u32x4*)(base + (size_t)(ai * 128 + m * 16) * ldc + bj * 128) = pack8(acc[ai][bj][m][0], acc[ai][bj][m][1]);
+    }
+};
+
+struct EpiF32Slab {
+    static constexpr bool PERM = false;
+    float* O; int ldc, sb, spm, spn;
+    __device__ __forceinline__ void operator()(AccRef acc, const Unit& u, int wr, int wc) const {
+        const int lane_ = lane_id(), fr = lane_ & 15, fq = lane_ >> 4;
+        float* base = O + (u.b * sb + u.pm * spm + u.pn * spn) + (wr * 64 + fr) * ldc + wc * 32 + fq * 4;
+#pragma unroll
+        for (int ai = 0; ai < 2; ++ai)
+#pragma unroll
+            for (int m = 0; m < 4; ++m)
+#pragma unroll
+                for (int bj = 0; bj < 2; ++bj)
+#pragma unroll
+                    for (int n = 0; n < 2; ++n) *(f32x4*)(base + (size_t)(ai * 128 + m * 16) * ldc + bj * 128 + n * 16) = acc[ai][bj][m][n];
     }
 };
 
@@ -268,19 +323,26 @@
                 }
         } else {
             const int act = (pn < 16) ? 0 : (pn < 96) ? 1 : (pn < 112) ? 0 : (pn < 128) ? 1 : 2;
-#pragma unroll
-            for (int ai = 0; ai < 2; ++ai)
-#pragma unroll
-                for (int m = 0; m < 4; ++m) { const int rg = ROWG(ai, m);
-#pragma unroll
-                    for (int bj = 0; bj < 2; ++bj) {
-                        f32x4 v0 = acc[ai][bj][m][0], v1 = acc[ai][bj][m][1];
-#pragma unroll
-                        for (int e = 0; e < 4; ++e) { const float s0 = sigm(v0[e]), s1 = sigm(v1[e]);
-                            v0[e] = act == 0 ? v0[e] : (act == 1 ? v0[e] * s0 : s0); v1[e] = act == 0 ? v1[e] : (act == 1 ? v1[e] * s1 : s1); }
-                        *(u32x4*)(zb + (size_t)rg * LDZ + bj * 128) = pack8(v0, v1);
-                    }
-                    asm volatile("" ::: "memory"); }
+            if (act == 0) {
+#pragma unroll
+                for (int ai = 0; ai < 2; ++ai)
+#pragma unroll
+                    for (int m = 0; m < 4; ++m) { const int rg = ROWG(ai, m);
+#pragma unroll
+                        for (int bj = 0; bj < 2; ++bj) *(u32x4*)(zb + (size_t)rg * LDZ + bj * 128) = pack8(acc[ai][bj][m][0], acc[ai][bj][m][1]); }
+            } else {
+                const bool is_silu = act == 1;
+#pragma unroll
+                for (int ai = 0; ai < 2; ++ai)
+#pragma unroll
+                    for (int m = 0; m < 4; ++m) { const int rg = ROWG(ai, m);
+#pragma unroll
+                        for (int bj = 0; bj < 2; ++bj) { f32x4 v0 = acc[ai][bj][m][0], v1 = acc[ai][bj][m][1];
+#pragma unroll
+                            for (int e = 0; e < 4; ++e) { const float s0 = sigm(v0[e]), s1 = sigm(v1[e]); v0[e] = is_silu ? v0[e] * s0 : s0; v1[e] = is_silu ? v1[e] * s1 : s1; }
+                            *(u32x4*)(zb + (size_t)rg * LDZ + bj * 128) = pack8(v0, v1); }
+                        asm volatile("" ::: "memory"); }
+            }
         }
     }
 };
@@ -344,7 +406,7 @@
                 for (int bj = 0; bj < 2; ++bj) { const f32x4 v0 = acc[ai][bj][m][0], v1 = acc[ai][bj][m][1];
                     s += (v0[0] * v0[0] + v0[1] * v0[1]) + (v0[2] * v0[2] + v0[3] * v0[3]) + (v1[0] * v1[0] + v1[1] * v1[1]) + (v1[2] * v1[2] + v1[3] * v1[3]);
                     *(u32x4*)(base + (size_t)rg * 8192 + bj * 128) = pack8(v0, v1); }
-                s += __shfl_xor(s, 16); s += __shfl_xor(s, 32);
+                s += shx(s, lane_, 16); s += shx(s, lane_, 32);
                 if (fq == 0) atomic_addf(RS + (size_t)u.b * SEQ + row0 + rg, s);
                 asm volatile("" ::: "memory");
             }
@@ -370,7 +432,7 @@
                     const u32x4 w = pack8(v0, v1);
                     s += (bf_lo(w.x) + bf_hi(w.x)) + (bf_lo(w.y) + bf_hi(w.y)) + (bf_lo(w.z) + bf_hi(w.z)) + (bf_lo(w.w) + bf_hi(w.w));
                     *(u32x4*)(base + (size_t)rg * 256 + bj * 128) = w; }
-                s += __shfl_xor(s, 16); s += __shfl_xor(s, 32);
+                s += shx(s, lane_, 16); s += shx(s, lane_, 32);
                 if (fq == 0) atomic_addf(RSm + (size_t)u.b * SEQ + row0 + rg, s);
                 asm volatile("" ::: "memory");
             }
@@ -424,14 +486,22 @@
 #pragma unroll
         for (int ai = 0; ai < 2; ++ai)
 #pragma unroll
-            for (int m = 0; m < 4; ++m) { const int row = row0 + ROWG(ai, m);
-#pragma unroll
-                for (int bj = 0; bj < 2; ++bj) { const u32x4 g = *(const u32x4*)(Zg + (size_t)row * LDZ + col0 + bj * 128);
-                    f32x4 v0 = acc[ai][bj][m][0] * bf4_lo(g), v1 = acc[ai][bj][m][1] * bf4_hi(g);
-                    float* mp = Mg + (size_t)row * DM + col0 + bj * 128;
-                    if (STAGE > 0) { v0 += *(const f32x4*)mp; v1 += *(const f32x4*)(mp + 4); }
-                    if (STAGE < 2) { *(f32x4*)mp = v0; *(f32x4*)(mp + 4) = v1; }
-                    else *(u32x4*)(Merged + (size_t)row * DM + col0 + bj * 128) = pack8(v0, v1); }
+            for (int mp = 0; mp < 2; ++mp) {
+                int row[2]; u32x4 g[2][2]; f32x4 p0[2][2], p1[2][2];
+#pragma unroll
+                for (int k = 0; k < 2; ++k) { row[k] = row0 + ROWG(ai, 2 * mp + k);
+#pragma unroll
+                    for (int bj = 0; bj < 2; ++bj) { g[k][bj] = *(const u32x4*)(Zg + (size_t)row[k] * LDZ + col0 + bj * 128);
+                        if (STAGE > 0) { const float* mp_ = Mg + (size_t)row[k] * DM + col0 + bj * 128; p0[k][bj] = *(const f32x4*)mp_; p1[k][bj] = *(const f32x4*)(mp_ + 4); } } }
+#pragma unroll
+                for (int k = 0; k < 2; ++k)
+#pragma unroll
+                    for (int bj = 0; bj < 2; ++bj) { const int m = 2 * mp + k;
+                        f32x4 v0 = acc[ai][bj][m][0] * bf4_lo(g[k][bj]), v1 = acc[ai][bj][m][1] * bf4_hi(g[k][bj]);
+                        if (STAGE > 0) { v0 += p0[k][bj]; v1 += p1[k][bj]; }
+                        float* mq = Mg + (size_t)row[k] * DM + col0 + bj * 128;
+                        if (STAGE < 2) { *(f32x4*)mq = v0; *(f32x4*)(mq + 4) = v1; }
+                        else *(u32x4*)(Merged + (size_t)row[k] * DM + col0 + bj * 128) = pack8(v0, v1); }
                 asm volatile("" ::: "memory"); }
     }
 };
@@ -452,7 +522,7 @@
                     for (int n = 0; n < 2; ++n) { const size_t off = (size_t)row * DM + col0 + bj * 128 + n * 16;
                         const f32x4 v = *(const f32x4*)(x + off) + acc[ai][bj][m][n]; *(f32x4*)(out + off) = v;
                         s += (v[0] * v[0] + v[1] * v[1]) + (v[2] * v[2] + v[3] * v[3]); }
-                s += __shfl_xor(s, 16); s += __shfl_xor(s, 32);
+                s += shx(s, lane_, 16); s += shx(s, lane_, 32);
                 if (fq == 0) atomic_addf(RSo + row, s);
                 asm volatile("" ::: "memory"); }
     }
@@ -522,27 +592,32 @@
 
 #define LDS_WAIT() asm volatile("s_waitcnt lgkmcnt(0)" ::: "memory")
 __device__ __forceinline__ void transpose_item(const float* W, int ldw, int col0, int k0, bf16_t* WT, int ldt, int row0, float scale, LAS float* scr, int lane) {
-#pragma unroll 8
-    for (int i = 0; i < 32; ++i) { const int kk = 2 * i + (lane >> 5); scr[kk * 33 + (lane & 31)] = W[(size_t)(k0 + kk) * ldw + col0 + (lane & 31)]; }
+    const int kr = lane >> 4, n4 = (lane & 15) * 4;
+    const float* src = W + (size_t)(k0 + kr) * ldw + col0 + n4;
+    f32x4 v[16];
+#pragma unroll
+    for (int i = 0; i < 16; ++i) v[i] = __builtin_nontemporal_load((const f32x4*)(src + (size_t)(4 * i) * ldw));
+#pragma unroll
+    for (int i = 0; i < 16; ++i) { LAS float* d = scr + (4 * i + kr) * 65 + n4; d[0] = v[i][0]; d[1] = v[i][1]; d[2] = v[i][2]; d[3] = v[i][3]; }
     LDS_WAIT(); asm volatile("" ::: "memory");
-    const int c = lane & 7;
-#pragma unroll
-    for (int j = 0; j < 4; ++j) { const int n = (lane >> 3) + 8 * j; const LAS float* s = scr + (8 * c) * 33 + n;
-        u32x4 o; o.x = cvt_pk_bf16(s[0 * 33] * scale, s[1 * 33] * scale); o.y = cvt_pk_bf16(s[2 * 33] * scale, s[3 * 33] * scale); o.z = cvt_pk_bf16(s[4 * 33] * scale, s[5 * 33] * scale); o.w = cvt_pk_bf16(s[6 * 33] * scale, s[7 * 33] * scale);
+    const int c = lane & 7, nl = lane >> 3;
+#pragma unroll
+    for (int j = 0; j < 8; ++j) { const int n = nl + 8 * j; const LAS float* q = scr + (8 * c) * 65 + n;
+        u32x4 o; o.x = cvt_pk_bf16(q[0 * 65] * scale, q[1 * 65] * scale); o.y = cvt_pk_bf16(q[2 * 65] * scale, q[3 * 65] * scale); o.z = cvt_pk_bf16(q[4 * 65] * scale, q[5 * 65] * scale); o.w = cvt_pk_bf16(q[6 * 65] * scale, q[7 * 65] * scale);
         *(u32x4*)(WT + (size_t)(row0 + n) * ldt + k0 + 8 * c) = o; }
     LDS_WAIT(); asm volatile("" ::: "memory");
 }
 __device__ __forceinline__ void transpose_job(const float* W, int K, int ldw, int coff, int ncols, bf16_t* WT, int roff, float scale, LAS float* scr, int lane, int gw, int ngw) {
-    const int nblk = ncols / 32, items = (K / 64) * nblk;
+    const int nblk = ncols / 64, items = (K / 64) * nblk;
     for (int it = gw; it < items; it += ngw) { const int kb = it / nblk, nb = it % nblk;
-        transpose_item(W, ldw, coff + 32 * nb, 64 * kb, WT, K, roff + 32 * nb, scale, scr, lane); }
+        transpose_item(W, ldw, coff + 64 * nb, 64 * kb, WT, K, roff + 64 * nb, scale, scr, lane); }
 }
 __device__ __forceinline__ void rms_row_to_bf16(const float* xrow, const float* g, bf16_t* orow, int lane) {
     const f32x4* xr = (const f32x4*)xrow + lane; const f32x4* gr = (const f32x4*)g + lane;
     f32x4 v[16]; float s = 0.f;
 #pragma unroll
     for (int j = 0; j < 16; ++j) { v[j] = xr[64 * j]; s += (v[j][0] * v[j][0] + v[j][1] * v[j][1]) + (v[j][2] * v[j][2] + v[j][3] * v[j][3]); }
-    const float rstd = 1.0f / sqrtf(wave_sum(s) * (1.0f / DM) + NORM_EPS);
+    const float rstd = 1.0f / sqrtf(wave_sum(s, lane) * (1.0f / DM) + NORM_EPS);
     u32x2* o8 = (u32x2*)orow + lane;
 #pragma unroll
     for (int j = 0; j < 16; ++j) { const f32x4 gg = gr[64 * j]; u32x2 w; w.x = cvt_pk_bf16(v[j][0] * rstd * gg[0], v[j][1] * rstd * gg[1]); w.y = cvt_pk_bf16(v[j][2] * rstd * gg[2], v[j][3] * rstd * gg[3]); o8[64 * j] = w; }
@@ -569,7 +644,7 @@
     {
         TIDS();
         const float* w_in = args.in[4];
-        LAS float* scr = (LAS float*)(lds + wave * 16384);
+        LAS float* scr = (LAS float*)(lds + wave * TR_TILE_BYTES);
         bf16_t* WtA = WSP(bf16_t, WS_WTA);
         transpose_job(w_in, DM, 53248, 0, 12288, WtA, 0, 1.0f, scr, lane, gw, ngw);
         transpose_job(w_in, DM, 53248, 12288, 4096, WtA, 12288, 0.0625f, scr, lane, gw, ngw);
@@ -600,38 +675,59 @@
     GRID_BAR();
 
     {
-        { Prob<DM, DM, DM / 64, 0, 0, 0, 0, 256 * DM, 0> p{WSP(bf16_t, WS_MEMN), WSP(bf16_t, WS_WK)}; pg8::BatchOrder S; S.init(1, 1, 16, G, bx);
-          pg8::EpiPlain E{WSP(bf16_t, WS_KM), DM, 0, 0, 256}; gemm_phase(lds, wave, p, S, E); }
-        { Prob<DM, DM, DM / 64, 256 * DM, 0, 0, 0, 0, 0> p{WSP(bf16_t, WS_WV), WSP(bf16_t, WS_MEMN)}; pg8::BatchOrder S; S.init(1, 16, 1, G, (bx + G - 16) % G);
-          pg8::EpiPlain E{WSP(bf16_t, WS_VMT), 256, 0, 256 * 256, 0}; gemm_phase(lds, wave, p, S, E); }
+        { Prob<DM, DM, 8, 0, 0, 512, 0, 256 * DM, 512> p{WSP(bf16_t, WS_MEMN), WSP(bf16_t, WS_WK)}; pg8::BatchOrder S; S.init(8, 1, 16, G, bx);
+          pg8::EpiF32Slab E{WSP(float, WS_KMP), DM, MEML * DM, 0, 256}; gemm_phase(lds, wave, p, S, E); }
+        { Prob<DM, DM, 8, 256 * DM, 0, 512, 0, 0, 512> p{WSP(bf16_t, WS_WV), WSP(bf16_t, WS_MEMN)}; pg8::BatchOrder S; S.init(8, 16, 1, G, bx >= 128 ? bx - 128 : (1 << 20));
+          pg8::EpiF32Slab E{WSP(float, WS_VMTP), 256, MEML * DM, 256 * 256, 0}; gemm_phase(lds, wave, p, S, E); }
         { Prob<DM, DM, DM / 64, 256 * DM, 0, 0, 0, 256 * DM, 0> p{WSP(bf16_t, WS_H), WSP(bf16_t, WS_WTA)}; pg8::StaticOrder S; S.init(SEQ / 256, LDZ / 256, G, bx);
-          pg8::EpiMain E{WSP(bf16_t, WS_Z), WSP(bf16_t, WS_PQ), WSP(bf16_t, WS_KDT), WSP(float, WS_ROPE), WSP(float, WS_ROPE) + (size_t)SEQ * 128}; gemm_phase(lds, wave, p, S, E); }
+          pg8::EpiMain E{WSP(bf16_t, WS_Z), WSP(bf16_t, WS_PQ), WSP(bf16_t, WS_KDT), WSP(float, WS_ROPE), WSP(float, WS_ROPE) + (size_t)SEQ * 128}; gemm_phase<BIG_ALIGN, BIG_SP2>(lds, wave, p, S, E); }
         { Prob<DM, DM, DM / 64, 256 * DM, 0, 0, 0, 256 * DM, 0> p{WSP(bf16_t, WS_WTV), WSP(bf16_t, WS_H)}; pg8::StaticOrder S; S.init(8192 / 256, SEQ / 256, G, bx);
-          pg8::EpiVt E{WSP(bf16_t, WS_VS)}; gemm_phase(lds, wave, p, S, E); }
+          pg8::EpiVt E{WSP(bf16_t, WS_VS)}; gemm_phase<BIG_ALIGN, BIG_SP2>(lds, wave, p, S, E); }
     }
     GRID_BAR();
 
     {
         {
             TIDS();
+            const float* slab = WSP(float, WS_KMP); bf16_t* dst = WSP(bf16_t, WS_KM);
+            for (size_t i = gt; i < (size_t)2 * MEML * DM / 4; i += ngt) {
+                const size_t which = i / (MEML * DM / 4), off = (i % (MEML * DM / 4)) * 4;
+                const float* sp = slab + which * ((size_t)8 * MEML * DM) + off;
+                f32x4 a = *(const f32x4*)sp;
+#pragma unroll
+                for (int k = 1; k < 8; ++k) a += *(const f32x4*)(sp + (size_t)k * MEML * DM);
+                u32x2 w; w.x = cvt_pk_bf16(a[0], a[1]); w.y = cvt_pk_bf16(a[2], a[3]);
+                *(u32x2*)(dst + which * ((size_t)MEML * DM) + off) = w;
+            }
+        }
+        {
+            TIDS();
             const bf16_t* Z = WSP(bf16_t, WS_Z); bf16_t* Mixed = WSP(bf16_t, WS_MIXED);
-            for (size_t i = gt; i < (size_t)SEQ * 512; i += ngt) {
-                const int c8 = (int)(i & 511), t = (int)(i >> 9), w = 2 << (c8 >> 7);
-                const int lo = (t - w + 1) > 0 ? (t - w + 1) : 0;
+            for (size_t i = gt; i < (size_t)(SEQ / 32) * 512; i += ngt) {
+                const int c8 = (int)(i & 511), t0 = (int)(i >> 9) * 32, w = 2 << (c8 >> 7);
                 const bf16_t* up = Z + ZO_U + c8 * 8;
                 f32x4 s0 = (f32x4){0.f, 0.f, 0.f, 0.f}, s1 = s0;
-                for (int s = lo; s < t; ++s) { const u32x4 v = *(const u32x4*)(up + (size_t)s * LDZ); s0 += bf4_lo(v); s1 += bf4_hi(v); }
-                const u32x4 vt = *(const u32x4*)(up + (size_t)t * LDZ); const f32x4 u0 = bf4_lo(vt), u1 = bf4_hi(vt);
-                const float rc = 1.0f / (float)(t - lo + 1);
-                *(u32x4*)(Mixed + (size_t)t * DM + c8 * 8) = pack8((s0 + u0) * rc - u0, (s1 + u1) * rc - u1);
+#pragma unroll
+                for (int k = 1; k <= 16; ++k) { const int tr = t0 - k; if (k <= w && tr >= 0) {     const u32x4 v = *(const u32x4*)(up + (size_t)tr * LDZ); s0 += bf4_lo(v); s1 += bf4_hi(v); } }
+#pragma unroll 1
+                for (int tt = 0; tt < 32; tt += 8) {
+                    u32x4 a[8], b[8];
+#pragma unroll
+                    for (int k = 0; k < 8; ++k) a[k] = *(const u32x4*)(up + (size_t)(t0 + tt + k) * LDZ);
+#pragma unroll
+                    for (int k = 0; k < 8; ++k) { const int tr = t0 + tt + k - w; b[k] = (u32x4){0u, 0u, 0u, 0u}; if (tr >= 0) b[k] = *(const u32x4*)(up + (size_t)tr * LDZ); }
+#pragma unroll
+                    for (int k = 0; k < 8; ++k) { const int t = t0 + tt + k; const f32x4 u0 = bf4_lo(a[k]), u1 = bf4_hi(a[k]);
+                        s0 += u0 - bf4_lo(b[k]); s1 += u1 - bf4_hi(b[k]);
+                        const float rc = 1.0f / (float)((t + 1) < w ? (t + 1) : w);
+                        *(u32x4*)(Mixed + (size_t)t * DM + c8 * 8) = pack8(s0 * rc - u0, s1 * rc - u1); }
+                }
             }
         }
         { Prob<512, 256, 4, 512 * 512, 256 * 512, NCH * 512 * 512, 256 * 256, 0, NCH * 256 * 256> p{WSP(bf16_t, WS_VS), WSP(bf16_t, WS_KDT)}; pg8::BatchOrder S; S.init(NH, NCH, 2, G, bx);
           pg8::EpiPlain E{WSP(bf16_t, WS_KVT), 256, NCH * 512 * 256, 512 * 256, 256 * 256}; gemm_phase(lds, wave, p, S, E); }
         { Prob<LDZ, LDZ, 4, 256 * LDZ, 0, 256, 256 * LDZ, 0, 256> p{WSP(bf16_t, WS_Z) + ZO_Q, WSP(bf16_t, WS_Z) + ZO_K}; pg8::BatchOrder S; S.init(NH, NCH, 1, G, bx);
           pg8::EpiScores E{WSP(bf16_t, WS_PQ)}; gemm_phase(lds, wave, p, S, E); }
-        { Prob<LDZ, DM, 16, 256 * LDZ, 0, 1024, 0, 0, 1024> p{WSP(bf16_t, WS_Z) + ZO_QM, WSP(bf16_t, WS_KM)}; pg8::BatchOrder S; S.init(4, SEQ / 256, 1, G, bx);
-          pg8::EpiMemS E{WSP(bf16_t, WS_PM), WSP(float, CTL_RSM)}; gemm_phase(lds, wave, p, S, E); }
     }
     GRID_BAR();
 
@@ -654,42 +750,48 @@
         }
         { Prob<DM, 1024, 16, 256 * DM, 0, 1024, 0, 256 * 1024, 1024 * 1024> p{WSP(bf16_t, WS_MIXED), WSP(bf16_t, WS_WG)}; pg8::BatchOrder S; S.init(4, SEQ / 256, 4, G, bx);
           pg8::EpiPool E{args.in[6], WSP(bf16_t, WS_Z) + ZO_SGP, WSP(bf16_t, WS_POOLOUT)}; gemm_phase(lds, wave, p, S, E); }
+        { Prob<LDZ, DM, 16, 256 * LDZ, 0, 1024, 0, 0, 1024> p{WSP(bf16_t, WS_Z) + ZO_QM, WSP(bf16_t, WS_KM)}; pg8::BatchOrder S; S.init(4, SEQ / 256, 1, G, bx);
+          pg8::EpiMemS E{WSP(bf16_t, WS_PM), WSP(float, CTL_RSM)}; gemm_phase(lds, wave, p, S, E); }
+    }
+    GRID_BAR();
+
+    {
+        { Prob<512, 512, 8, 256 * 512, 0, SEQ * 512, 512 * 512, 256 * 512, NCH * 512 * 512> p{WSP(bf16_t, WS_PQ), WSP(bf16_t, WS_VS)}; pg8::BatchOrder S; S.init(NH, NCH, 2, G, bx);
+        pg8::EpiRetOut E{WSP(bf16_t, WS_O), WSP(float, CTL_RS)}; gemm_phase(lds, wave, p, S, E); }
         { Prob<256, 256, 4, 256 * 256, 0, SEQ * 256, 0, 256 * 256, 1024 * 256> p{WSP(bf16_t, WS_PM), WSP(bf16_t, WS_VMT)}; pg8::BatchOrder S; S.init(4, SEQ / 256, 4, G, bx);
           pg8::EpiMemPV E{WSP(float, CTL_RSM), WSP(bf16_t, WS_Z) + ZO_SGM, WSP(bf16_t, WS_MEMOUT)}; gemm_phase(lds, wave, p, S, E); }
-    }
-    GRID_BAR();
-
-    {
-        Prob<512, 512, 8, 256 * 512, 0, SEQ * 512, 512 * 512, 256 * 512, NCH * 512 * 512> p{WSP(bf16_t, WS_PQ), WSP(bf16_t, WS_VS)}; pg8::BatchOrder S; S.init(NH, NCH, 2, G, bx);
-        pg8::EpiRetOut E{WSP(bf16_t, WS_O), WSP(float, CTL_RS)}; gemm_phase(lds, wave, p, S, E);
     }
     GRID_BAR();
 
     {
         TIDS();
         const float* RS = WSP(float, CTL_RS); const bf16_t* Ob = WSP(bf16_t, WS_O); const bf16_t* Z = WSP(bf16_t, WS_Z); bf16_t* RetOut = WSP(bf16_t, WS_RETOUT);
-        for (size_t i = gt; i < (size_t)SEQ * 1024; i += ngt) {
-            const int c8 = (int)(i & 1023), t = (int)(i >> 10), h = c8 >> 6;
-            const float rstd = 1.0f / sqrtf(RS[(size_t)h * SEQ + t] * (1.0f / DV) + NORM_EPS);
-            const u32x4 o = *(const u32x4*)(Ob + (size_t)t * 8192 + c8 * 8), g = *(const u32x4*)(Z + (size_t)t * LDZ + ZO_SGR + c8 * 8);
-            *(u32x4*)(RetOut + (size_t)t * 8192 + c8 * 8) = pack8(bf4_lo(o) * rstd * bf4_lo(g), bf4_hi(o) * rstd * bf4_hi(g));
+        for (size_t i0 = gt; i0 < (size_t)SEQ * 1024; i0 += 4 * ngt) {
+            u32x4 o[4], g[4]; float rs[4];
+#pragma unroll
+            for (int k = 0; k < 4; ++k) { const size_t i = i0 + k * ngt; if (i < (size_t)SEQ * 1024) { const int c8 = (int)(i & 1023), t = (int)(i >> 10);
+                o[k] = *(const u32x4*)(Ob + (size_t)t * 8192 + c8 * 8); g[k] = *(const u32x4*)(Z + (size_t)t * LDZ + ZO_SGR + c8 * 8); rs[k] = RS[(size_t)(c8 >> 6) * SEQ + t]; } }
+#pragma unroll
+            for (int k = 0; k < 4; ++k) { const size_t i = i0 + k * ngt; if (i < (size_t)SEQ * 1024) { const int c8 = (int)(i & 1023), t = (int)(i >> 10);
+                const float rstd = 1.0f / sqrtf(rs[k] * (1.0f / DV) + NORM_EPS);
+                *(u32x4*)(RetOut + (size_t)t * 8192 + c8 * 8) = pack8(bf4_lo(o[k]) * rstd * bf4_lo(g[k]), bf4_hi(o[k]) * rstd * bf4_hi(g[k])); } }
         }
     }
     GRID_BAR();
 
     {
         { Prob<DM, DM, DM / 64, 256 * DM, 0, 0, 0, 256 * DM, 0> p{WSP(bf16_t, WS_POOLOUT), WSP(bf16_t, WS_WPP)}; pg8::StaticOrder S; S.init(SEQ / 256, DM / 256, G, bx);
-          pg8::EpiProj<0> E{WSP(bf16_t, WS_Z) + ZO_AP, WSP(float, WS_MG), WSP(bf16_t, WS_MERGED)}; gemm_phase(lds, wave, p, S, E); }
+          pg8::EpiProj<0> E{WSP(bf16_t, WS_Z) + ZO_AP, WSP(float, WS_MG), WSP(bf16_t, WS_MERGED)}; gemm_phase<BIG_ALIGN, BIG_SP2>(lds, wave, p, S, E); }
         { Prob<8192, 8192, 8192 / 64, 256 * 8192, 0, 0, 0, 256 * 8192, 0> p{WSP(bf16_t, WS_RETOUT), WSP(bf16_t, WS_WPR)}; pg8::StaticOrder S; S.init(SEQ / 256, DM / 256, G, bx);
-          pg8::EpiProj<1> E{WSP(bf16_t, WS_Z) + ZO_AR, WSP(float, WS_MG), WSP(bf16_t, WS_MERGED)}; gemm_phase(lds, wave, p, S, E); }
+          pg8::EpiProj<1> E{WSP(bf16_t, WS_Z) + ZO_AR, WSP(float, WS_MG), WSP(bf16_t, WS_MERGED)}; gemm_phase<BIG_ALIGN, BIG_SP2>(lds, wave, p, S, E); }
         { Prob<DM, DM, DM / 64, 256 * DM, 0, 0, 0, 256 * DM, 0> p{WSP(bf16_t, WS_MEMOUT), WSP(bf16_t, WS_WPM)}; pg8::StaticOrder S; S.init(SEQ / 256, DM / 256, G, bx);
-          pg8::EpiProj<2> E{WSP(bf16_t, WS_Z) + ZO_AM, WSP(float, WS_MG), WSP(bf16_t, WS_MERGED)}; gemm_phase(lds, wave, p, S, E); }
+          pg8::EpiProj<2> E{WSP(bf16_t, WS_Z) + ZO_AM, WSP(float, WS_MG), WSP(bf16_t, WS_MERGED)}; gemm_phase<BIG_ALIGN, BIG_SP2>(lds, wave, p, S, E); }
     }
     GRID_BAR();
 
     {
         Prob<DM, DM, DM / 64, 256 * DM, 0, 0, 0, 256 * DM, 0> p{WSP(bf16_t, WS_MERGED), WSP(bf16_t, WS_WO)}; pg8::StaticOrder S; S.init(SEQ / 256, DM / 256, G, bx);
-        pg8::EpiOutProj E{args.in[0], args.out, WSP(float, CTL_RSO)}; gemm_phase(lds, wave, p, S, E);
+        pg8::EpiOutProj E{args.in[0], args.out, WSP(float, CTL_RSO)}; gemm_phase<BIG_ALIGN, BIG_SP2>(lds, wave, p, S, E);
     }
     GRID_BAR();
 
@@ -697,12 +799,17 @@
         TIDS();
         const bool bad = xb_ld(ctl + CW_BAR + XB_TMO) != 0u;
         const float* RSo = WSP(float, CTL_RSO); const float* norm_f = args.in[13]; float* out = args.out;
-        for (size_t i = gt; i < (size_t)SEQ * 1024; i += ngt) {
-            const int c4 = (int)(i & 1023), t = (int)(i >> 10);
-            const float rstd = 1.0f / sqrtf(RSo[t] * (1.0f / DM) + NORM_EPS);
-            f32x4 v = *(const f32x4*)(out + (size_t)t * DM + c4 * 4) * rstd * *(const f32x4*)(norm_f + c4 * 4);
-            if (bad) v = (f32x4){__builtin_nanf(""), __builtin_nanf(""), __builtin_nanf(""), __builtin_nanf("")};
-            *(f32x4*)(out + (size_t)t * DM + c4 * 4) = v;
+        const float qn = __builtin_nanf("");
+        for (size_t i0 = gt; i0 < (size_t)SEQ * 1024; i0 += 4 * ngt) {
+            f32x4 v[4], nf[4]; float rs[4];
+#pragma unroll
+            for (int k = 0; k < 4; ++k) { const size_t i = i0 + k * ngt; if (i < (size_t)SEQ * 1024) { const int c4 = (int)(i & 1023), t = (int)(i >> 10);
+                v[k] = *(const f32x4*)(out + (size_t)t * DM + c4 * 4); nf[k] = *(const f32x4*)(norm_f + c4 * 4); rs[k] = RSo[t]; } }
+#pragma unroll
+            for (int k = 0; k < 4; ++k) { const size_t i = i0 + k * ngt; if (i < (size_t)SEQ * 1024) { const int c4 = (int)(i & 1023), t = (int)(i >> 10);
+                const float rstd = 1.0f / sqrtf(rs[k] * (1.0f / DM) + NORM_EPS);
+                f32x4 r = v[k] * rstd * nf[k]; if (bad) r = (f32x4){qn, qn, qn, qn};
+                *(f32x4*)(out + (size_t)t * DM + c4 * 4) = r; } }
         }
     }
 }
```
